# Performance work log

Measured on AMD Instinct MI355X. Metric: run time of the kernel, lower is better.

Reference implementation:

```python
"""One inference step (2 trunk layers) of a Hymba-style hybrid decoder with parallel head groups.

Each layer: x += W_out(concat[SWA-GQA+sinks | HGRN2 | retention](RMSNorm(x) @ W_in)); x += SwiGLU(RMSNorm(x)).
16 learned meta tokens are prepended to prompt sequences (positions 0..15, prompt tokens at 16..SEQ+15).

Inputs:
  x_prompt   (BATCH, SEQ, D_MODEL)
  x_sample   (DEC_BATCH, DEC_SEQ, D_MODEL)   positions PAST_LEN..PAST_LEN+DEC_SEQ-1
  cache_k    (DEPTH, DEC_BATCH, W, N_KV_A, HEAD_DIM_A)   W = min(WINDOW, PAST_LEN); last W keys (post QK-norm + rotary)
  cache_v    (DEPTH, DEC_BATCH, W, N_KV_A, HEAD_DIM_A)
  state_hgrn (DEPTH, DEC_BATCH, H_B, DK_B, DV_B)
  state_ret  (DEPTH, DEC_BATCH, H_C, DK_C, DV_C)
  followed by the weights.
Output tuple:
  (y_prompt (BATCH, SEQ, D_MODEL), y_sample (DEC_BATCH, DEC_SEQ, D_MODEL),
   new_cache_k_prompt (DEPTH, BATCH, W, N_KV_A, HEAD_DIM_A), new_cache_v_prompt (same),
   new_state_hgrn_prompt (DEPTH, BATCH, H_B, DK_B, DV_B), new_state_ret_prompt (DEPTH, BATCH, H_C, DK_C, DV_C),
   new_cache_k_sample (DEPTH, DEC_BATCH, W, N_KV_A, HEAD_DIM_A), new_cache_v_sample (same),
   new_state_hgrn_sample (DEPTH, DEC_BATCH, H_B, DK_B, DV_B), new_state_ret_sample (DEPTH, DEC_BATCH, H_C, DK_C, DV_C))
"""
import math, functools
import jax, jax.numpy as jnp
from jax import lax
import numpy as np

D_MODEL = 2048
BATCH = 2
SEQ = 4096
DEPTH = 2
DEC_BATCH = 32
DEC_SEQ = 4
PAST_LEN = 16384

N_META = 16
EPS = 1e-6
NEG_INF = -1e30
LB_FLOOR = 1e-30
WINDOW = 128
ATTN_BLOCK = 128
HEAD_DIM_A = 64
N_HEADS_A = (D_MODEL // 2) // HEAD_DIM_A
N_KV_A = 4
GROUP_A = N_HEADS_A // N_KV_A
N_ROT = HEAD_DIM_A // 4
ROPE_THETA = 500000.0
H_B = 4
DK_B = 128
DV_B = (D_MODEL // 4) // H_B
H_C = 4
DK_C = (D_MODEL // 4) // H_C
DV_C = DK_C
RET_THETA = 10000.0
CHUNK = 64
Q_A_W = N_HEADS_A * HEAD_DIM_A
KV_A_W = N_KV_A * HEAD_DIM_A
W_B = H_B * DK_B
W_C = H_C * DK_C
IN_SIZES = (Q_A_W, KV_A_W, KV_A_W, W_B, W_B, H_B * DV_B, H_B * DV_B, W_C, W_C, H_C * DV_C, H_C * DV_C)
D_IN = sum(IN_SIZES)
D_MIX = Q_A_W + H_B * DV_B + H_C * DV_C
D_FF = -(-8 * D_MODEL // (3 * 256)) * 256


def _rmsnorm(x, g):
    xf = x.astype(jnp.float32)
    y = xf * lax.rsqrt(jnp.mean(xf * xf, axis=-1, keepdims=True) + EPS)
    return (y * g.astype(jnp.float32)).astype(x.dtype)


def _rope(x, pos, n_rot, theta):
    half = n_rot // 2
    inv = theta ** (-jnp.arange(half, dtype=jnp.float32) * (2.0 / n_rot))
    ang = pos.astype(jnp.float32)[:, None] * inv[None, :]
    cos = jnp.cos(ang)[:, None, :]
    sin = jnp.sin(ang)[:, None, :]
    xf = x.astype(jnp.float32)
    x1 = xf[..., :half]
    x2 = xf[..., half:n_rot]
    parts = [x1 * cos - x2 * sin, x2 * cos + x1 * sin]
    if n_rot < x.shape[-1]:
        parts.append(xf[..., n_rot:])
    return jnp.concatenate(parts, axis=-1).astype(x.dtype)


def _lower_bounds(lb_param):
    p = jax.nn.softmax(lb_param.astype(jnp.float32), axis=0)
    return jnp.cumsum(p, axis=0) - p[0]


def _mixer_inputs(h, pos, w_in_l, qn, kn, lb):
    B, T, _ = h.shape
    idx = np.cumsum(IN_SIZES)[:-1].tolist()
    qa, ka, va, qb, fb, ib, gb, qc, kc, vc, gc = jnp.split(h @ w_in_l, idx, axis=-1)
    qa = _rope(_rmsnorm(qa.reshape(B, T, N_HEADS_A, HEAD_DIM_A), qn), pos, N_ROT, ROPE_THETA)
    ka = _rope(_rmsnorm(ka.reshape(B, T, N_KV_A, HEAD_DIM_A), kn), pos, N_ROT, ROPE_THETA)
    va = va.reshape(B, T, N_KV_A, HEAD_DIM_A)
    lbf = lb.astype(jnp.float32)
    log_lb = jnp.log(jnp.maximum(lbf, LB_FLOOR))
    logf = jnp.logaddexp(log_lb, jnp.log1p(-lbf) + jax.nn.log_sigmoid(fb.astype(jnp.float32)))
    kb = (-jnp.expm1(logf)).reshape(B, T, H_B, DK_B)
    logf = logf.reshape(B, T, H_B, DK_B)
    qb = jax.nn.silu(qb).reshape(B, T, H_B, DK_B)
    vb = ib.reshape(B, T, H_B, DV_B)
    qc = _rope(qc.reshape(B, T, H_C, DK_C), pos, DK_C, RET_THETA)
    kc = _rope(kc.reshape(B, T, H_C, DK_C), pos, DK_C, RET_THETA) * (DK_C ** -0.5)
    vc = vc.reshape(B, T, H_C, DV_C)
    return (qa, ka, va), (qb, kb, vb, logf), (qc, kc, vc), gb, gc


def _sink_attend(q, k, v, mask, sinks):
    scale = q.shape[-1] ** -0.5
    s = jnp.einsum('...qhgd,...khd->...hgqk', q.astype(jnp.float32), k.astype(jnp.float32)) * scale
    s = jnp.where(mask, s, NEG_INF)
    sk = sinks.astype(jnp.float32)[:, :, None, None]
    m = jnp.maximum(jnp.max(s, axis=-1, keepdims=True), sk)
    p = jnp.exp(s - m)
    w = p / (jnp.sum(p, axis=-1, keepdims=True) + jnp.exp(sk - m))
    return jnp.einsum('...hgqk,...khd->...qhgd', w, v.astype(jnp.float32))


def _swa_prompt(q, k, v, sinks):
    B, L, H, D = q.shape
    pad = ATTN_BLOCK - N_META
    nb = (L + pad) // ATTN_BLOCK

    def blocks(a):
        a = jnp.pad(a, ((0, 0), (pad, 0), (0, 0), (0, 0)))
        return a.reshape((B, nb, ATTN_BLOCK) + a.shape[2:])

    qb = blocks(q).reshape(B, nb, ATTN_BLOCK, N_KV_A, GROUP_A, D)
    kb = blocks(k)
    vb = blocks(v)
    kk = jnp.concatenate([jnp.concatenate([jnp.zeros_like(kb[:, :1]), kb[:, :-1]], axis=1), kb], axis=2)
    vv = jnp.concatenate([jnp.concatenate([jnp.zeros_like(vb[:, :1]), vb[:, :-1]], axis=1), vb], axis=2)
    qpos = (jnp.arange(nb * ATTN_BLOCK) - pad).reshape(nb, ATTN_BLOCK)
    kpos = jnp.concatenate([qpos - ATTN_BLOCK, qpos], axis=1)
    d = qpos[:, :, None] - kpos[:, None, :]
    mask = (kpos[:, None, :] >= 0) & (d >= 0) & (d < WINDOW)
    o = _sink_attend(qb, kk, vv, mask[:, None, None], sinks.reshape(N_KV_A, GROUP_A))
    return o.reshape(B, nb * ATTN_BLOCK, H * D)[:, pad:]


def _swa_sample(q, k, v, ck, cv, sinks):
    B, T, H, D = q.shape
    W = ck.shape[1]
    kk = jnp.concatenate([ck, k], axis=1)
    vv = jnp.concatenate([cv, v], axis=1)
    qpos = PAST_LEN + jnp.arange(T)
    kpos = jnp.concatenate([PAST_LEN - W + jnp.arange(W), qpos])
    d = qpos[:, None] - kpos[None, :]
    mask = (d >= 0) & (d < WINDOW)
    o = _sink_attend(q.reshape(B, T, N_KV_A, GROUP_A, D), kk, vv, mask, sinks.reshape(N_KV_A, GROUP_A))
    return o.reshape(B, T, H * D), kk[:, -W:], vv[:, -W:]


def _hgrn_chunk(S, q, k, v, logf):
    q, k, v, logf = (a.astype(jnp.float32) for a in (q, k, v, logf))
    L = q.shape[1]
    G = jnp.cumsum(logf, axis=1)
    inter = jnp.einsum('blhk,bhkv->blhv', q * jnp.exp(G), S)
    causal = jnp.tril(jnp.ones((L, L), bool))[None, :, :, None, None]
    diff = G[:, :, None] - G[:, None, :]
    dec = jnp.where(causal, jnp.exp(jnp.where(causal, diff, 0.0)), 0.0)
    a = jnp.sum(q[:, :, None] * k[:, None, :] * dec, axis=-1)
    intra = jnp.einsum('bqsh,bshv->bqhv', a, v)
    g_last = G[:, -1]
    S_new = jnp.exp(g_last)[..., None] * S + jnp.einsum('bshk,bshv->bhkv', k * jnp.exp(g_last[:, None] - G), v)
    return S_new, inter + intra


def _ret_chunk(lg, S, q, k, v):
    q, k, v = (a.astype(jnp.float32) for a in (q, k, v))
    L = q.shape[1]
    j = jnp.arange(L, dtype=jnp.float32)
    inter = jnp.einsum('blhk,bhkv->blhv', q, S) * jnp.exp((j + 1.0)[:, None] * lg)[None, :, :, None]
    rel = j[:, None] - j[None, :]
    causal = rel >= 0
    dec = jnp.where(causal[..., None], jnp.exp(jnp.where(causal, rel, 0.0)[..., None] * lg), 0.0)
    a = jnp.einsum('bqhk,bshk->bqsh', q, k) * dec
    intra = jnp.einsum('bqsh,bshv->bqhv', a, v)
    tail = jnp.exp((L - 1.0 - j)[:, None] * lg)
    S_new = jnp.exp(L * lg)[None, :, None, None] * S + jnp.einsum('bshk,bshv->bhkv', k * tail[None, :, :, None], v)
    return S_new, inter + intra


def _chunked(fn, S0, seqs):
    B = seqs[0].shape[0]
    S, o_head = fn(S0, *[a[:, :N_META] for a in seqs])
    rest = [a[:, N_META:] for a in seqs]
    n = rest[0].shape[1] // CHUNK
    xs = tuple(jnp.moveaxis(a.reshape((B, n, CHUNK) + a.shape[2:]), 1, 0) for a in rest)
    S, o = lax.scan(lambda s, c: fn(s, *c), S, xs)
    o = jnp.moveaxis(o, 0, 1).reshape((B, n * CHUNK) + o.shape[3:])
    return S, jnp.concatenate([o_head, o], axis=1)


def _finish(x, attn, ob, gb, oc, gc, hn, rn, w_o, nf, wg, wu, wd):
    B, T, _ = x.shape
    yb = (_rmsnorm(ob, hn) * jax.nn.silu(gb.reshape(B, T, H_B, DV_B).astype(jnp.float32))).reshape(B, T, H_B * DV_B)
    yc = (_rmsnorm(oc, rn) * jax.nn.silu(gc.reshape(B, T, H_C, DV_C).astype(jnp.float32))).reshape(B, T, H_C * DV_C)
    mix = jnp.concatenate([attn.astype(jnp.float32), yb, yc], axis=-1)
    x = x + (mix @ w_o).astype(x.dtype)
    h2 = _rmsnorm(x, nf)
    ff = (jax.nn.silu(h2 @ wg) * (h2 @ wu)) @ wd
    return x + ff.astype(x.dtype)


def setup_inputs(seed: int = 0) -> dict:
    key = jax.random.key(seed)
    ks = jax.random.split(key, 20)
    W = min(WINDOW, PAST_LEN)

    def nrm(k, shape, scale):
        return jax.random.normal(k, shape, jnp.float32) * scale

    return {
        'x_prompt': nrm(ks[0], (BATCH, SEQ, D_MODEL), 1.0),
        'x_sample': nrm(ks[1], (DEC_BATCH, DEC_SEQ, D_MODEL), 1.0),
        'cache_k': nrm(ks[2], (DEPTH, DEC_BATCH, W, N_KV_A, HEAD_DIM_A), 1.0),
        'cache_v': nrm(ks[3], (DEPTH, DEC_BATCH, W, N_KV_A, HEAD_DIM_A), 1.0),
        'state_hgrn': nrm(ks[4], (DEPTH, DEC_BATCH, H_B, DK_B, DV_B), 0.5),
        'state_ret': nrm(ks[5], (DEPTH, DEC_BATCH, H_C, DK_C, DV_C), 0.5),
        'meta_tokens': nrm(ks[6], (N_META, D_MODEL), 1.0),
        'norm_mix': 1.0 + nrm(ks[7], (DEPTH, D_MODEL), 0.02),
        'norm_ffn': 1.0 + nrm(ks[8], (DEPTH, D_MODEL), 0.02),
        'w_in': nrm(ks[9], (DEPTH, D_MODEL, D_IN), D_MODEL ** -0.5),
        'q_norm': 1.0 + nrm(ks[10], (DEPTH, HEAD_DIM_A), 0.02),
        'k_norm': 1.0 + nrm(ks[11], (DEPTH, HEAD_DIM_A), 0.02),
        'attn_sinks': nrm(ks[12], (DEPTH, N_HEADS_A), 0.5),
        'hgrn_lb': nrm(ks[13], (DEPTH, W_B), 0.5),
        'hgrn_norm': 1.0 + nrm(ks[14], (DEPTH, DV_B), 0.02),
        'ret_norm': 1.0 + nrm(ks[15], (DEPTH, DV_C), 0.02),
        'w_out': nrm(ks[16], (DEPTH, D_MIX, D_MODEL), D_MIX ** -0.5),
        'w_gate': nrm(ks[17], (DEPTH, D_MODEL, D_FF), D_MODEL ** -0.5),
        'w_up': nrm(ks[18], (DEPTH, D_MODEL, D_FF), D_MODEL ** -0.5),
        'w_down': nrm(ks[19], (DEPTH, D_FF, D_MODEL), D_FF ** -0.5),
    }


def reference(x_prompt, x_sample, cache_k, cache_v, state_hgrn, state_ret, meta_tokens, norm_mix, norm_ffn,
              w_in, q_norm, k_norm, attn_sinks, hgrn_lb, hgrn_norm, ret_norm, w_out, w_gate, w_up, w_down):
    lbs = _lower_bounds(hgrn_lb)
    lg = jnp.log1p(-jnp.exp2(-5.0 - jnp.arange(H_C, dtype=jnp.float32)))
    ret_fn = functools.partial(_ret_chunk, lg)

    B = x_prompt.shape[0]
    meta = jnp.broadcast_to(meta_tokens.astype(x_prompt.dtype)[None], (B, N_META, meta_tokens.shape[-1]))
    xp = jnp.concatenate([meta, x_prompt], axis=1)
    L = xp.shape[1]
    W_p = min(WINDOW, L)
    pos_p = jnp.arange(L)
    xs = x_sample
    pos_s = PAST_LEN + jnp.arange(xs.shape[1])

    ck_p, cv_p, sh_p, sr_p = [], [], [], []
    ck_s, cv_s, sh_s, sr_s = [], [], [], []
    for l in range(DEPTH):
        h = _rmsnorm(xp, norm_mix[l])
        (qa, ka, va), (qb, kb, vb, lf), (qc, kc, vc), gb, gc = _mixer_inputs(h, pos_p, w_in[l], q_norm[l], k_norm[l], lbs[l])
        attn = _swa_prompt(qa, ka, va, attn_sinks[l])
        sb, ob = _chunked(_hgrn_chunk, jnp.zeros((B, H_B, DK_B, DV_B), jnp.float32), (qb, kb, vb, lf))
        sc, oc = _chunked(ret_fn, jnp.zeros((B, H_C, DK_C, DV_C), jnp.float32), (qc, kc, vc))
        xp = _finish(xp, attn, ob, gb, oc, gc, hgrn_norm[l], ret_norm[l], w_out[l], norm_ffn[l], w_gate[l], w_up[l], w_down[l])
        ck_p.append(ka[:, -W_p:])
        cv_p.append(va[:, -W_p:])
        sh_p.append(sb)
        sr_p.append(sc)

        h = _rmsnorm(xs, norm_mix[l])
        (qa, ka, va), (qb, kb, vb, lf), (qc, kc, vc), gb, gc = _mixer_inputs(h, pos_s, w_in[l], q_norm[l], k_norm[l], lbs[l])
        attn, nk, nv = _swa_sample(qa, ka, va, cache_k[l], cache_v[l], attn_sinks[l])
        sb, ob = _hgrn_chunk(state_hgrn[l].astype(jnp.float32), qb, kb, vb, lf)
        sc, oc = ret_fn(state_ret[l].astype(jnp.float32), qc, kc, vc)
        xs = _finish(xs, attn, ob, gb, oc, gc, hgrn_norm[l], ret_norm[l], w_out[l], norm_ffn[l], w_gate[l], w_up[l], w_down[l])
        ck_s.append(nk)
        cv_s.append(nv)
        sh_s.append(sb)
        sr_s.append(sc)

    y_prompt = xp[:, N_META:]
    y_sample = xs
    return (y_prompt, y_sample,
            jnp.stack(ck_p), jnp.stack(cv_p), jnp.stack(sh_p), jnp.stack(sr_p),
            jnp.stack(ck_s), jnp.stack(cv_s), jnp.stack(sh_s), jnp.stack(sr_s))
```

## Files before the change

### kernel.hip

```cpp
#include <hip/hip_runtime.h>
#include <hip/hip_cooperative_groups.h>
#include <cstdio>
#include <cstdint>
#include <cmath>
namespace cg = cooperative_groups;

#define LAS __attribute__((address_space(3)))
typedef unsigned short bf16_t;
typedef short bf16x8 __attribute__((ext_vector_type(8)));
typedef float f32x4 __attribute__((ext_vector_type(4)));
typedef unsigned u32x2 __attribute__((ext_vector_type(2)));
typedef unsigned u32x4 __attribute__((ext_vector_type(4)));

constexpr int D = 2048, DIN = 5632, DFF = 5632, LP = 4112, NPROMPT = 2 * LP  , NSAMP = 128, NTOK = NPROMPT + NSAMP  , MP = 8448;
constexpr int PAST = 16384;
constexpr float EPS = 1e-6f;
constexpr int C_QA = 0, C_KA = 1024, C_VA = 1280, C_QB = 1536, C_FB = 2048, C_IB = 2560, C_GB = 3072, C_QC = 3584, C_KC = 4096, C_VC = 4608, C_GC = 5120;
constexpr size_t O_YP = 0, O_YS = 16777216, O_CKP = 17039360, O_CVP = 17170432, O_SHP = 17301504, O_SRP = 17563648, O_CKS = 17825792, O_CVS = 19922944, O_SHS = 22020096, O_SRS = 26214400;
constexpr size_t SZ_WIN = (size_t)DIN * D * 2, SZ_WOUT = (size_t)D * D * 2, SZ_WGU = (size_t)2 * DFF * D * 2, SZ_WD = (size_t)D * DFF * 2;
constexpr size_t WS_WIN = 0, WS_WOUT = WS_WIN + SZ_WIN, WS_WGU = WS_WOUT + SZ_WOUT, WS_WD = WS_WGU + SZ_WGU;
constexpr size_t WS_X = WS_WD + SZ_WD;
constexpr size_t WS_ACT = WS_X + (size_t)MP * D * 4;
constexpr size_t WS_P = WS_ACT + (size_t)MP * D * 2;
constexpr size_t WS_INTRA = WS_P + (size_t)MP * DIN * 2;
constexpr size_t WS_QI = WS_INTRA + (size_t)MP * 1024 * 4;
constexpr int NITEM = 648;
constexpr size_t WS_LS = WS_QI + (size_t)MP * 1024 * 2;
constexpr size_t WS_DEC = WS_LS + (size_t)2 * NITEM * 16384 * 4;
constexpr size_t WS_CTL = WS_DEC + (size_t)NITEM * 128 * 4;
constexpr size_t CTL_BYTES = 196608;
constexpr size_t WS_RSF_OFF = 65536;
constexpr size_t WS_HB_OFF = 42467328;
constexpr size_t WS_WIN2 = WS_CTL + CTL_BYTES, WS_WOUT2 = WS_WIN2 + SZ_WIN, WS_WD2 = WS_WOUT2 + SZ_WOUT;
constexpr size_t WS_END = WS_WD2 + SZ_WD;

constexpr int LDS_BYTES = 147456;

struct Params;
struct Params {
    const float *x_prompt, *x_sample, *cache_k, *cache_v, *state_hgrn, *state_ret, *meta, *norm_mix, *norm_ffn, *w_in, *q_norm, *k_norm, *sinks, *hgrn_lb,
        *hgrn_norm, *ret_norm, *w_out, *w_gate, *w_up, *w_down;
    float* out; unsigned char* ws;
    int ph_lo, ph_hi, dummy, li;
};

__constant__ float INV_A[8] = {1.000000000e+00f, 1.939227432e-01f, 3.760603070e-02f, 7.292664610e-03f, 1.414213562e-03f, 2.742481884e-04f, 5.318295734e-05f, 1.031338525e-05f};
__constant__ float INV_C[64] = {1.000000000e+00f, 8.659643531e-01f, 7.498942018e-01f, 6.493816376e-01f, 5.623413324e-01f, 4.869675338e-01f, 4.216965139e-01f, 3.651741147e-01f, 3.162277639e-01f, 2.738419771e-01f, 2.371373773e-01f, 2.053525001e-01f, 1.778279394e-01f, 1.539926529e-01f, 1.333521456e-01f, 1.154781953e-01f, 1.000000015e-01f, 8.659642935e-02f, 7.498942316e-02f, 6.493816525e-02f, 5.623413250e-02f, 4.869675264e-02f, 4.216964915e-02f, 3.651741147e-02f, 3.162277490e-02f, 2.738419548e-02f, 2.371373773e-02f, 2.053525113e-02f, 1.778279431e-02f, 1.539926510e-02f, 1.333521400e-02f, 1.154781971e-02f, 9.999999776e-03f, 8.659643121e-03f, 7.498942316e-03f, 6.493816152e-03f, 5.623413250e-03f, 4.869675264e-03f, 4.216964822e-03f, 3.651741194e-03f, 3.162277630e-03f, 2.738419687e-03f, 2.371373819e-03f, 2.053525066e-03f, 1.778279431e-03f, 1.539926510e-03f, 1.333521446e-03f, 1.154782018e-03f, 1.000000047e-03f, 8.659643354e-04f, 7.498941850e-04f, 6.493816036e-04f, 5.623413017e-04f, 4.869675322e-04f, 4.216965172e-04f, 3.651741135e-04f, 3.162277571e-04f, 2.738419571e-04f, 2.371373703e-04f, 2.053525095e-04f, 1.778279402e-04f, 1.539926598e-04f, 1.333521504e-04f, 1.154782003e-04f};
__constant__ float LG[4] = {-3.174869716e-02f, -1.574835740e-02f, -7.843177766e-03f, -3.913899418e-03f};

typedef const Params __attribute__((address_space(4)))* KP;

__device__ __forceinline__ unsigned pk2(float lo, float hi);
__device__ __forceinline__ unsigned f2bf(float f) { return pk2(f, 0.f) & 0xffffu; }
typedef float f32x2_t __attribute__((ext_vector_type(2)));
typedef __bf16 bf16x2_t __attribute__((ext_vector_type(2)));
__device__ __forceinline__ unsigned pk2(float lo, float hi) { const f32x2_t v = {lo, hi}; const bf16x2_t b = __builtin_convertvector(v, bf16x2_t); return __builtin_bit_cast(unsigned, b); }
__device__ __forceinline__ unsigned f2bf_sw(float f) { unsigned u = __builtin_bit_cast(unsigned, f); return (u + 0x7fffu + ((u >> 16) & 1u)) >> 16; }
__device__ __forceinline__ unsigned pk2_sw(float lo, float hi) { return f2bf_sw(lo) | (f2bf_sw(hi) << 16); }
__device__ __forceinline__ float bf_lo(unsigned u) { return __builtin_bit_cast(float, u << 16); }
__device__ __forceinline__ float bf_hi(unsigned u) { return __builtin_bit_cast(float, u & 0xffff0000u); }
__device__ __forceinline__ float wave_sum(float v) {
#pragma unroll
    for (int o = 1; o < 64; o <<= 1) v += __shfl_xor(v, o);
    return v;
}
__device__ __forceinline__ float siluf(float x) { return x * __builtin_amdgcn_rcpf(1.f + __expf(-x)); }
__device__ __forceinline__ void sincos_red(float ang, float& s, float& c) {
    const float n = rintf(ang * 0.15915494309189535f);
    float r = fmaf(-n, 6.2831854820251465f, ang);
    r = fmaf(-n, -1.7484555e-7f, r);
    s = __sinf(r); c = __cosf(r);
}
#define LDS_WAIT() asm volatile("s_waitcnt lgkmcnt(0)" ::: "memory")

namespace pg8 {
constexpr int BM = 256, BK = 64, HALF = 128, HTB = HALF * BK * 2, NXCD = 8, WGM = 8;
__host__ __device__ __forceinline__ int lds_byte(int r, int c) { const int st = (r >> 4) * 2 + (c >> 5), rr = r & 15, cc = c & 31, ob = rr * 64 + cc * 2; return st * 1024 + (ob ^ (((ob >> 9) & 1) << 5)); }
__host__ __device__ __forceinline__ void stage_rc(int b, int& R, int& C) { const int st = b / 1024, sb = b % 1024, swz = sb ^ (((sb >> 9) & 1) << 5); R = (st >> 1) * 16 + swz / 64; C = (st & 1) * 32 + (swz % 64) / 2; }
struct Unit { int pm, pn, k0, nt; };
struct Gemm { const bf16_t* A; const bf16_t* Bt; int M, N, K; };
struct StaticOrder {
    int nM, nN, nwg, G, c, ntk, nExtra;
    __device__ __forceinline__ void init(int M, int N, int K, int G_, int c_, bool tail) { nM = M / BM; nN = N / BM; ntk = K / BK; G = G_; c = c_; nExtra = 0; if (tail) { nM -= 1; nExtra = nN * (ntk / 8); } nwg = nM * nN; }
    __device__ __forceinline__ bool next(int i, Unit& u) const {
        const long L = (long)i * G + c; const bool full = L < nwg; const int ei = full ? 0 : (int)(L - nwg);
        if (!full && ei >= nExtra) return false;
        int wgid = full ? (int)L : 0; { const int q = nwg / NXCD, r = nwg % NXCD, xcd = wgid % NXCD, off = wgid / NXCD; wgid = (xcd < r ? xcd * (q + 1) : r * (q + 1) + (xcd - r) * q) + off; }
        const int nig = WGM * nN, gid = wgid / nig, fm = gid * WGM, gsz = (nM - fm) < WGM ? (nM - fm) : WGM;
        const int pmf = fm + ((wgid % nig) % gsz), pnf = (wgid % nig) / gsz;
        u.pm = full ? pmf : nM; u.pn = full ? pnf : (ei % nN); u.k0 = full ? 0 : 8 * (ei / nN); u.nt = full ? ntk : 8; return true;
    }
};
struct EpiBf16 {
    bf16_t* O; int ldc;
    __device__ __forceinline__ void operator()(const f32x4 (&acc)[2][2][4][2], const Unit& u, int wr, int wc, int fr, int fq) const {
        const int row0 = u.pm * BM + wr * 64 + fr, col0 = u.pn * BM + wc * 32 + 8 * fq;
#pragma unroll
        for (int ai = 0; ai < 2; ++ai)
#pragma unroll
            for (int m = 0; m < 4; ++m) { bf16_t* rowp = O + (size_t)(row0 + ai * HALF + m * 16) * ldc + col0;
#pragma unroll
                for (int bj = 0; bj < 2; ++bj) { const f32x4 v0 = acc[ai][bj][m][0], v1 = acc[ai][bj][m][1]; u32x4 w; w.x = pk2(v0[0], v0[1]); w.y = pk2(v0[2], v0[3]); w.z = pk2(v1[0], v1[1]); w.w = pk2(v1[2], v1[3]);
                    *(u32x4*)(rowp + bj * HALF) = w; } }
    }
};
struct EpiResid {
    float* X; float* out; int ntk; float* part; const float* in_meta; const float* in_prompt; bf16_t* hb; const float* gvec; float* rs;
    __device__ __forceinline__ void operator()(const f32x4 (&acc)[2][2][4][2], const Unit& u, int wr, int wc, int fr, int fq) const {
        const int row0 = u.pm * BM + wr * 64 + fr, col0 = u.pn * BM + wc * 32 + 8 * fq;
        if (u.nt != ntk) {
            float* pb = part + (size_t)(u.k0 >> 3) * (160 * D);
#pragma unroll
            for (int ai = 0; ai < 2; ++ai)
#pragma unroll
                for (int m = 0; m < 4; ++m) { const int r = wr * 64 + fr + ai * HALF + m * 16; float* xr = pb + (size_t)r * D + col0;
                    if (r < 160) {
#pragma unroll
                        for (int bj = 0; bj < 2; ++bj)
#pragma unroll
                            for (int n = 0; n < 2; ++n) *(f32x4*)(xr + bj * HALF + n * 4) = acc[ai][bj][m][n]; } }
            return;
        }
        f32x4 gg[2][2];
        if (hb) {
#pragma unroll
            for (int bj = 0; bj < 2; ++bj)
#pragma unroll
                for (int n = 0; n < 2; ++n) gg[bj][n] = *(const f32x4*)(gvec + col0 + bj * HALF + n * 4); }
#pragma unroll
        for (int ai = 0; ai < 2; ++ai)
#pragma unroll
            for (int m = 0; m < 4; ++m) { const int row = row0 + ai * HALF + m * 16; float* xr = X + (size_t)row * D + col0; float* orow = nullptr; const float* src = xr; float ss = 0.f;
                const int b = row / LP, t = row - b * LP;
                if (out) { if (t >= 16) orow = out + O_YP + ((size_t)(b * 4096 + t - 16)) * D + col0; }
                if (in_prompt) src = (t < 16) ? in_meta + (size_t)t * D + col0 : in_prompt + ((size_t)(b * 4096 + t - 16)) * D + col0;
#pragma unroll
                for (int bj = 0; bj < 2; ++bj) { f32x4 v[2];
#pragma unroll
                    for (int n = 0; n < 2; ++n) { v[n] = *(const f32x4*)(src + bj * HALF + n * 4) + acc[ai][bj][m][n]; *(f32x4*)(xr + bj * HALF + n * 4) = v[n]; if (orow) *(f32x4*)(orow + bj * HALF + n * 4) = v[n]; }
                    if (hb) { ss += ((v[0][0] * v[0][0] + v[0][1] * v[0][1]) + (v[0][2] * v[0][2] + v[0][3] * v[0][3])) + ((v[1][0] * v[1][0] + v[1][1] * v[1][1]) + (v[1][2] * v[1][2] + v[1][3] * v[1][3]));
                        const f32x4 h0 = v[0] * gg[bj][0], h1 = v[1] * gg[bj][1]; u32x4 hw; hw.x = pk2(h0[0], h0[1]); hw.y = pk2(h0[2], h0[3]); hw.z = pk2(h1[0], h1[1]); hw.w = pk2(h1[2], h1[3]);
                        *(u32x4*)(hb + (size_t)row * D + col0 + bj * HALF) = hw; } }
                if (hb) { ss += __shfl_xor(ss, 16); ss += __shfl_xor(ss, 32); if (fq == 0) atomicAdd(rs + row, ss); } }
    }
};
struct EpiSwiglu {
    bf16_t* U; const float* rs;
    __device__ __forceinline__ void operator()(const f32x4 (&acc)[2][2][4][2], const Unit& u, int wr, int wc, int fr, int fq) const {
        const int row0 = u.pm * BM + wr * 64 + fr, col0 = u.pn * 128 + wc * 32 + 8 * fq;
#pragma unroll
        for (int ai = 0; ai < 2; ++ai)
#pragma unroll
            for (int m = 0; m < 4; ++m) { bf16_t* rowp = U + (size_t)(row0 + ai * HALF + m * 16) * DFF + col0;
                const float r = rsqrtf(rs[row0 + ai * HALF + m * 16] * (1.f / D) + EPS);
                const f32x4 g0 = acc[ai][0][m][0] * r, u0 = acc[ai][0][m][1] * r, g1 = acc[ai][1][m][0] * r, u1 = acc[ai][1][m][1] * r; u32x4 w;
                w.x = pk2(siluf(g0[0]) * u0[0], siluf(g0[1]) * u0[1]); w.y = pk2(siluf(g0[2]) * u0[2], siluf(g0[3]) * u0[3]);
                w.z = pk2(siluf(g1[0]) * u1[0], siluf(g1[1]) * u1[1]); w.w = pk2(siluf(g1[2]) * u1[2], siluf(g1[3]) * u1[3]);
                *(u32x4*)rowp = w; }
    }
};

template <class Epi>
__device__ __forceinline__ void gemm_phase(LAS unsigned char* lds, const Gemm g, const StaticOrder& S, const Epi& E, const int tid) {
    const int wid = __builtin_amdgcn_readfirstlane(tid >> 6), lane = tid & 63, wr = wid >> 2, wc = wid & 3, fr = lane & 15, fq = lane >> 4;
    const int K = g.K;
    unsigned voffA[2];
#pragma unroll
    for (int i = 0; i < 2; ++i) { int R, C; stage_rc(tid * 16 + i * 8192, R, C); voffA[i] = (unsigned)(R * K + C) * 2u; }
    const size_t kstep = (size_t)(BK * 2);
    const size_t hstep = (size_t)HALF * K * 2;
    const size_t tstep = 2 * hstep;
    const unsigned ldsw = (unsigned)wid * 1024u;
    const int aoff = lds_byte(wr * 64 + fr, fq * 8), boff = lds_byte(wc * 32 + fr, fq * 8);
#define PG8_SA(b, h) (((b) * 2 + (h)) * HTB)
#define PG8_SB(b, h) ((4 + (b) * 2 + (h)) * HTB)
#define PG8_STAGE(bufoff, gbase, voff) do { _Pragma("unroll") for (int _i = 0; _i < 2; ++_i) \
        __builtin_amdgcn_global_load_lds((const unsigned*)((const char*)(gbase) + (voff)[_i]), (LAS unsigned*)(lds + (bufoff) + ldsw + _i * 8192), 16, 0, 0); } while (0)
#define PG8_LDA(dst, b, h) do { _Pragma("unroll") for (int m = 0; m < 4; ++m) _Pragma("unroll") for (int k = 0; k < 2; ++k) dst[m][k] = *(const LAS bf16x8*)(lds + PG8_SA(b, h) + aoff + m * 2048 + k * 1024); } while (0)
#define PG8_LDB(dst, b, h) do { _Pragma("unroll") for (int n = 0; n < 2; ++n) _Pragma("unroll") for (int k = 0; k < 2; ++k) dst[n][k] = *(const LAS bf16x8*)(lds + PG8_SB(b, h) + boff + n * 2048 + k * 1024); } while (0)
#define PG8_MMA(ai, bj, At, Bt) do { __builtin_amdgcn_s_setprio(1); _Pragma("unroll") for (int m = 0; m < 4; ++m) _Pragma("unroll") for (int n = 0; n < 2; ++n) _Pragma("unroll") for (int k = 0; k < 2; ++k) \
        acc[ai][bj][m][n] = __builtin_amdgcn_mfma_f32_16x16x32_bf16(Bt[n][k], At[m][k], acc[ai][bj][m][n], 0, 0, 0); __builtin_amdgcn_s_setprio(0); } while (0)
#define PG8_WAIT_V(n) asm volatile("s_waitcnt vmcnt(" #n ")" ::: "memory")
#define PG8_WAIT_L(n) asm volatile("s_waitcnt lgkmcnt(" #n ")" ::: "memory")
#define PG8_BAR __builtin_amdgcn_s_barrier()
#define PG8_SCHED __builtin_amdgcn_sched_barrier(0)
    Unit cur, nxt; int ui = 0;
    if (!S.next(0, cur)) return;
    f32x4 acc[2][2][4][2];
#pragma unroll
    for (int a = 0; a < 2; ++a)
#pragma unroll
        for (int b = 0; b < 2; ++b)
#pragma unroll
            for (int m = 0; m < 4; ++m)
#pragma unroll
                for (int n = 0; n < 2; ++n) acc[a][b][m][n] = (f32x4){0.f, 0.f, 0.f, 0.f};
    bf16x8 At[4][2], B0[2][2], B1[2][2];
    const char* cA = (const char*)g.A + (size_t)cur.pm * tstep + (size_t)cur.k0 * kstep; const char* cB = (const char*)g.Bt + (size_t)cur.pn * tstep + (size_t)cur.k0 * kstep;
    PG8_STAGE(PG8_SB(0, 0), cB, voffA); PG8_STAGE(PG8_SB(0, 1), cB + hstep, voffA); PG8_STAGE(PG8_SA(0, 0), cA, voffA); PG8_STAGE(PG8_SA(0, 1), cA + hstep, voffA);
    if (wr == 1) PG8_BAR;
    PG8_WAIT_V(2); PG8_BAR;
    PG8_STAGE(PG8_SB(1, 0), cB + kstep, voffA); PG8_STAGE(PG8_SA(1, 0), cA + kstep, voffA); PG8_STAGE(PG8_SB(1, 1), cB + hstep + kstep, voffA);
    PG8_WAIT_V(6); PG8_BAR;
    for (;;) {
        const bool has_next = S.next(ui + 1, nxt);
        const char* nA = has_next ? (const char*)g.A + (size_t)nxt.pm * tstep + (size_t)nxt.k0 * kstep : cA; const char* nB = has_next ? (const char*)g.Bt + (size_t)nxt.pn * tstep + (size_t)nxt.k0 * kstep : cB;
        const int nt = cur.nt;
        for (int t = 0; t < nt; t += 2) {
            const bool last = (t == nt - 2);
            const char* a1 = cA + (size_t)(t + 1) * kstep;
            const char* a2 = last ? nA : cA + (size_t)(t + 2) * kstep; const char* b2 = last ? nB : cB + (size_t)(t + 2) * kstep;
            const char* a3 = a2 + kstep; const char* b3 = b2 + kstep;
            PG8_LDB(B0, 0, 0); PG8_LDB(B1, 0, 1); PG8_SCHED; PG8_LDA(At, 0, 0); PG8_STAGE(PG8_SA(1, 1), a1 + hstep, voffA);
            PG8_WAIT_V(8); PG8_WAIT_L(0); PG8_BAR; PG8_MMA(0, 0, At, B0); PG8_MMA(0, 1, At, B1); PG8_BAR; PG8_SCHED;
            PG8_LDA(At, 0, 1); PG8_STAGE(PG8_SB(0, 0), b2, voffA); PG8_STAGE(PG8_SB(0, 1), b2 + hstep, voffA); PG8_STAGE(PG8_SA(0, 0), a2, voffA);
            PG8_WAIT_V(8); PG8_WAIT_L(0); PG8_BAR; PG8_MMA(1, 0, At, B0); PG8_MMA(1, 1, At, B1); PG8_BAR; PG8_SCHED;
            PG8_LDB(B0, 1, 0); PG8_LDB(B1, 1, 1); PG8_SCHED; PG8_LDA(At, 1, 0); PG8_STAGE(PG8_SA(0, 1), a2 + hstep, voffA);
            PG8_WAIT_V(8); PG8_WAIT_L(0); PG8_BAR; PG8_MMA(0, 0, At, B0); PG8_MMA(0, 1, At, B1); PG8_BAR; PG8_SCHED;
            PG8_LDA(At, 1, 1); PG8_STAGE(PG8_SB(1, 0), b3, voffA); PG8_STAGE(PG8_SB(1, 1), b3 + hstep, voffA); PG8_STAGE(PG8_SA(1, 0), a3, voffA);
            PG8_WAIT_V(8); PG8_WAIT_L(0); PG8_BAR; PG8_MMA(1, 0, At, B0); PG8_MMA(1, 1, At, B1); PG8_BAR; PG8_SCHED;
        }
        if (wr == 0) PG8_BAR;
        E(acc, cur, wr, wc, fr, fq);
        if (!has_next) break;
#pragma unroll
        for (int a = 0; a < 2; ++a)
#pragma unroll
            for (int b = 0; b < 2; ++b)
#pragma unroll
                for (int m = 0; m < 4; ++m)
#pragma unroll
                    for (int n = 0; n < 2; ++n) acc[a][b][m][n] = (f32x4){0.f, 0.f, 0.f, 0.f};
        cur = nxt; cA = nA; cB = nB; ++ui;
        if (wr == 1) PG8_BAR;
    }
    PG8_WAIT_V(0);
    PG8_BAR;
#undef PG8_SA
#undef PG8_SB
#undef PG8_STAGE
#undef PG8_LDA
#undef PG8_LDB
#undef PG8_MMA
#undef PG8_WAIT_V
#undef PG8_WAIT_L
#undef PG8_BAR
#undef PG8_SCHED
}
}

__device__ __forceinline__ void transpose_item(const float* W, int K, int N, bf16_t* WT, int mode, LAS float* scr, int item, int lane) {
    const int nblk = N / 64, kb = item / nblk, nb = item - kb * nblk, k0 = 64 * kb, n0 = 64 * nb;
    const int lr = lane >> 4, lc = (lane & 15) * 4;
    f32x4 v[16];
#pragma unroll
    for (int i = 0; i < 16; ++i) v[i] = *(const f32x4*)(W + (size_t)(k0 + 4 * i + lr) * N + n0 + lc);
#pragma unroll
    for (int i = 0; i < 16; ++i) { LAS float* d = scr + (4 * i + lr) * 65 + lc; d[0] = v[i][0]; d[1] = v[i][1]; d[2] = v[i][2]; d[3] = v[i][3]; }
    LDS_WAIT();
    const int c = lane & 7;
#pragma unroll
    for (int j = 0; j < 8; ++j) { const int n = (lane >> 3) + 8 * j; const LAS float* s = scr + (8 * c) * 65 + n;
        u32x4 o; o.x = pk2(s[0 * 65], s[1 * 65]); o.y = pk2(s[2 * 65], s[3 * 65]); o.z = pk2(s[4 * 65], s[5 * 65]); o.w = pk2(s[6 * 65], s[7 * 65]);
        const int nn = n0 + n;
        const int orow = (mode == 0) ? nn
                       : (mode == 3) ? ((nn & ~31) + 16 * ((nn & 7) >> 2) + 4 * ((nn & 31) >> 3) + (nn & 3))
                       : (256 * (nn >> 7) + 128 * ((nn & 7) >> 2) + 32 * ((nn & 127) >> 5) + 16 * (mode - 1) + 4 * ((nn & 31) >> 3) + (nn & 3));
        *(u32x4*)(WT + (size_t)orow * K + k0 + 8 * c) = o; }
    LDS_WAIT();
}
__device__ __forceinline__ void norm_row(const float* xrow, const float* g, bf16_t* orow, float* xcopy, int lane, const float* part, int nparts, float* rs_out = nullptr) {
    f32x4 v[8]; float s = 0.f;
#pragma unroll
    for (int j = 0; j < 8; ++j) v[j] = xrow ? ((const f32x4*)xrow)[lane + 64 * j] : (f32x4){0.f, 0.f, 0.f, 0.f};
    for (int kp = 0; kp + 3 < nparts; kp += 4) {
        f32x4 t[4][8];
#pragma unroll
        for (int q = 0; q < 4; ++q)
#pragma unroll
            for (int j = 0; j < 8; ++j) t[q][j] = ((const f32x4*)(part + (size_t)(kp + q) * (160 * D)))[lane + 64 * j];
#pragma unroll
        for (int q = 0; q < 4; ++q)
#pragma unroll
            for (int j = 0; j < 8; ++j) v[j] = v[j] + t[q][j]; }
    for (int kp = nparts & ~3; kp < nparts; ++kp) {
#pragma unroll
        for (int j = 0; j < 8; ++j) v[j] = v[j] + ((const f32x4*)(part + (size_t)kp * (160 * D)))[lane + 64 * j]; }
#pragma unroll
    for (int j = 0; j < 8; ++j) s += (v[j][0] * v[j][0] + v[j][1] * v[j][1]) + (v[j][2] * v[j][2] + v[j][3] * v[j][3]);
    const float tot = wave_sum(s); const float r = rs_out ? 1.f : rsqrtf(tot * (1.f / D) + EPS);
    if (rs_out && lane == 0) *rs_out = tot;
#pragma unroll
    for (int j = 0; j < 8; ++j) { const f32x4 gg = ((const f32x4*)g)[lane + 64 * j]; u32x2 w; w.x = pk2(v[j][0] * r * gg[0], v[j][1] * r * gg[1]); w.y = pk2(v[j][2] * r * gg[2], v[j][3] * r * gg[3]);
        ((u32x2*)orow)[lane + 64 * j] = w; if (xcopy) ((f32x4*)xcopy)[lane + 64 * j] = v[j]; }
}

__device__ __forceinline__ void norm_row2(const float* x0, const float* x1, const float* g, bf16_t* o0, bf16_t* o1, float* c0, float* c1, int lane) {
    f32x4 a[8], b[8]; float s0 = 0.f, s1 = 0.f;
#pragma unroll
    for (int j = 0; j < 8; ++j) a[j] = x0 ? ((const f32x4*)x0)[lane + 64 * j] : (f32x4){0.f, 0.f, 0.f, 0.f};
#pragma unroll
    for (int j = 0; j < 8; ++j) b[j] = x1 ? ((const f32x4*)x1)[lane + 64 * j] : (f32x4){0.f, 0.f, 0.f, 0.f};
#pragma unroll
    for (int j = 0; j < 8; ++j) { s0 += (a[j][0] * a[j][0] + a[j][1] * a[j][1]) + (a[j][2] * a[j][2] + a[j][3] * a[j][3]); s1 += (b[j][0] * b[j][0] + b[j][1] * b[j][1]) + (b[j][2] * b[j][2] + b[j][3] * b[j][3]); }
    const float r0 = rsqrtf(wave_sum(s0) * (1.f / D) + EPS), r1 = rsqrtf(wave_sum(s1) * (1.f / D) + EPS);
#pragma unroll
    for (int j = 0; j < 8; ++j) { const f32x4 gg = ((const f32x4*)g)[lane + 64 * j]; u32x2 w;
        w.x = pk2(a[j][0] * r0 * gg[0], a[j][1] * r0 * gg[1]); w.y = pk2(a[j][2] * r0 * gg[2], a[j][3] * r0 * gg[3]); ((u32x2*)o0)[lane + 64 * j] = w; if (c0) ((f32x4*)c0)[lane + 64 * j] = a[j];
        w.x = pk2(b[j][0] * r1 * gg[0], b[j][1] * r1 * gg[1]); w.y = pk2(b[j][2] * r1 * gg[2], b[j][3] * r1 * gg[3]); ((u32x2*)o1)[lane + 64 * j] = w; if (c1) ((f32x4*)c1)[lane + 64 * j] = b[j]; }
}

__device__ __forceinline__ bf16x8 frag(const LAS bf16_t* base, int row0, int ld, int k0, int fr, int fq) { return *(const LAS bf16x8*)(base + (row0 + fr) * ld + k0 + fq * 8); }
typedef short v4i16_t __attribute__((ext_vector_type(4)));
__device__ __forceinline__ bf16x8 frag_tr(const LAS bf16_t* base, int ld, int k0, int n0, int lane) {
    const LAS bf16_t* a = base + (k0 + (lane >> 4) * 8 + ((lane >> 2) & 3)) * ld + n0 + 4 * (lane & 3);
    const v4i16_t lo = __builtin_amdgcn_ds_read_tr16_b64_v4i16((LAS v4i16_t*)a), hi = __builtin_amdgcn_ds_read_tr16_b64_v4i16((LAS v4i16_t*)(a + 4 * ld));
    return (bf16x8){lo[0], lo[1], lo[2], lo[3], hi[0], hi[1], hi[2], hi[3]};
}
#define MFMA16(a, b, c) __builtin_amdgcn_mfma_f32_16x16x32_bf16((a), (b), (c), 0, 0, 0)

__device__ __forceinline__ void attn_item(KP p, int l, int it, LAS unsigned char* lds, int tid) {
    const int lane = tid & 63, w = tid >> 6, fr = lane & 15, fq = lane >> 4;
    LAS bf16_t* Qs = (LAS bf16_t*)lds;
    LAS bf16_t* Ks = (LAS bf16_t*)(lds + 36864);
    LAS bf16_t* Vt = (LAS bf16_t*)(lds + 64512);
    LAS float* CS = (LAS float*)(lds + 92160);
    const bf16_t* P = (const bf16_t*)(p->ws + WS_P);
    bf16_t* MIX = (bf16_t*)(p->ws + WS_ACT);
    const bool samp = it >= 520;
    int b, hkv, q0pos, nq, rowq0;
    if (!samp) { b = it / 260; const int rem = it - b * 260; hkv = rem / 65; const int ch = rem - hkv * 65; q0pos = ch ? 16 + 64 * (ch - 1) : 0; nq = ch ? 64 : 16; rowq0 = b * LP + q0pos; }
    else { const int s = it - 520; b = s >> 2; hkv = s & 3; q0pos = PAST; nq = 4; rowq0 = NPROMPT + b * 4; }
    const int sub = tid & 15, r16 = tid >> 4;
    const f32x4 kn = *(const f32x4*)(p->k_norm + l * 64 + sub * 4), qn = *(const f32x4*)(p->q_norm + l * 64 + sub * 4);
    f32x4 kv[6], vv[6]; u32x2 qraw[8];
    if (!samp) {
#pragma unroll
        for (int ps = 0; ps < 6; ++ps) { const int pos = q0pos - 128 + ps * 32 + r16; const bf16_t* pr = P + (size_t)(b * LP + (pos < 0 ? 0 : pos)) * DIN + hkv * 64 + sub * 4;
            const u32x2 a = *(const u32x2*)(pr + C_KA), c = *(const u32x2*)(pr + C_VA);
            kv[ps] = (f32x4){bf_lo(a.x), bf_hi(a.x), bf_lo(a.y), bf_hi(a.y)}; vv[ps] = (f32x4){bf_lo(c.x), bf_hi(c.x), bf_lo(c.y), bf_hi(c.y)};
            if (pos < 0) { kv[ps] = (f32x4){0.f, 0.f, 0.f, 0.f}; vv[ps] = (f32x4){0.f, 0.f, 0.f, 0.f}; } }
    } else {
#pragma unroll
        for (int ps = 0; ps < 4; ++ps) { const int j = ps * 32 + r16; const size_t o = ((size_t)((l * 32 + b) * 128 + j)) * 256 + hkv * 64 + sub * 4; kv[ps] = *(const f32x4*)(p->cache_k + o); vv[ps] = *(const f32x4*)(p->cache_v + o); }
        { kv[4] = (f32x4){0.f, 0.f, 0.f, 0.f}; vv[4] = kv[4]; kv[5] = kv[4]; vv[5] = kv[4];
          if (r16 < 4) { const bf16_t* pr = P + (size_t)(NPROMPT + b * 4 + r16) * DIN + hkv * 64 + sub * 4; const u32x2 a = *(const u32x2*)(pr + C_KA), c = *(const u32x2*)(pr + C_VA);
              kv[4] = (f32x4){bf_lo(a.x), bf_hi(a.x), bf_lo(a.y), bf_hi(a.y)}; vv[4] = (f32x4){bf_lo(c.x), bf_hi(c.x), bf_lo(c.y), bf_hi(c.y)}; } }
    }
#pragma unroll
    for (int ps = 0; ps < 8; ++ps) { const int rowl = ps * 32 + r16, g = rowl >> 6, t = rowl & 63; qraw[ps] = (u32x2){0u, 0u};
        if (t < nq) qraw[ps] = *(const u32x2*)(P + (size_t)(rowq0 + t) * DIN + C_QA + (hkv * 4 + g) * 64 + sub * 4); }
#pragma unroll
    for (int r = 0; r < 3; ++r) { const int e = tid + r * 512; const int pos = q0pos - 128 + (e >> 3); float s, c; sincos_red((float)pos * INV_A[e & 7], s, c); CS[2 * e] = c; CS[2 * e + 1] = s; }
    __syncthreads();
#pragma unroll
    for (int ps = 0; ps < 6; ++ps) {
        const int j = ps * 32 + r16; const int pos = q0pos - 128 + j;
        const bool proc = samp ? (j >= 128 && j < 132) : (pos >= 0);
        f32x4 k4 = kv[ps]; const f32x4 v4 = vv[ps];
        float ss = (k4[0] * k4[0] + k4[1] * k4[1]) + (k4[2] * k4[2] + k4[3] * k4[3]);
        ss += __shfl_xor(ss, 1); ss += __shfl_xor(ss, 2); ss += __shfl_xor(ss, 4); ss += __shfl_xor(ss, 8);
        if (proc) { const float r = rsqrtf(ss * (1.f / 64.f) + EPS); k4 = k4 * r * kn; }
        f32x4 pt; pt[0] = __shfl_xor(k4[0], 2); pt[1] = __shfl_xor(k4[1], 2); pt[2] = __shfl_xor(k4[2], 2); pt[3] = __shfl_xor(k4[3], 2);
        { const LAS f32x4* cs = (const LAS f32x4*)(CS + (j * 8 + (sub & 1) * 4) * 2); const f32x4 c01 = cs[0], c23 = cs[1];
          const float cc[4] = {c01[0], c01[2], c23[0], c23[2]}, sn[4] = {c01[1], c01[3], c23[1], c23[3]};
          if (proc && sub < 4) {
#pragma unroll
              for (int e = 0; e < 4; ++e) k4[e] = (sub < 2) ? (k4[e] * cc[e] - pt[e] * sn[e]) : (k4[e] * cc[e] + pt[e] * sn[e]); } }
        u32x2 kw; kw.x = pk2(k4[0], k4[1]); kw.y = pk2(k4[2], k4[3]); *(LAS u32x2*)(Ks + j * 72 + sub * 4) = kw;
        { u32x2 vw; vw.x = pk2(v4[0], v4[1]); vw.y = pk2(v4[2], v4[3]); *(LAS u32x2*)(Vt + j * 72 + sub * 4) = vw; }
        if (!samp) { if (j >= 128 && pos >= LP - 128) { const size_t o = ((size_t)((l * 2 + b) * 128 + pos - (LP - 128))) * 256 + hkv * 64 + sub * 4; *(f32x4*)(p->out + O_CKP + o) = k4; *(f32x4*)(p->out + O_CVP + o) = v4; } }
        else if (j >= 4 && j < 132) { const size_t o = ((size_t)((l * 32 + b) * 128 + j - 4)) * 256 + hkv * 64 + sub * 4; *(f32x4*)(p->out + O_CKS + o) = k4; *(f32x4*)(p->out + O_CVS + o) = v4; }
    }
#pragma unroll
    for (int ps = 0; ps < 8; ++ps) {
        const int rowl = ps * 32 + r16, t = rowl & 63;
        f32x4 q4 = (f32x4){bf_lo(qraw[ps].x), bf_hi(qraw[ps].x), bf_lo(qraw[ps].y), bf_hi(qraw[ps].y)};
        float ss = (q4[0] * q4[0] + q4[1] * q4[1]) + (q4[2] * q4[2] + q4[3] * q4[3]);
        ss += __shfl_xor(ss, 1); ss += __shfl_xor(ss, 2); ss += __shfl_xor(ss, 4); ss += __shfl_xor(ss, 8);
        { const float r = rsqrtf(ss * (1.f / 64.f) + EPS); q4 = q4 * r * qn; }
        f32x4 pt; pt[0] = __shfl_xor(q4[0], 2); pt[1] = __shfl_xor(q4[1], 2); pt[2] = __shfl_xor(q4[2], 2); pt[3] = __shfl_xor(q4[3], 2);
        { const LAS f32x4* cs = (const LAS f32x4*)(CS + ((128 + t) * 8 + (sub & 1) * 4) * 2); const f32x4 c01 = cs[0], c23 = cs[1];
          const float cc[4] = {c01[0], c01[2], c23[0], c23[2]}, sn[4] = {c01[1], c01[3], c23[1], c23[3]};
          if (sub < 4) {
#pragma unroll
              for (int e = 0; e < 4; ++e) q4[e] = (sub < 2) ? (q4[e] * cc[e] - pt[e] * sn[e]) : (q4[e] * cc[e] + pt[e] * sn[e]); } }
        q4 = q4 * 0.125f;
        u32x2 qw; qw.x = pk2(q4[0], q4[1]); qw.y = pk2(q4[2], q4[3]); *(LAS u32x2*)(Qs + rowl * 72 + sub * 4) = qw;
    }
    __syncthreads();
    const int tb = (w & 1) * 32, g = w >> 1, hq = hkv * 4 + g;
    const float sk = p->sinks[l * 16 + hq];
    const int jlo = samp ? 0 : (128 - q0pos);
#pragma unroll 1
    for (int mt = 0; mt < 2; ++mt) {
        if (tb + mt * 16 >= nq) continue;
        const int rb = w * 32 + mt * 16;
        const bf16x8 qb0 = frag(Qs, rb, 72, 0, fr, fq), qb1 = frag(Qs, rb, 72, 32, fr, fq);
        f32x4 sacc[12];
        const int T0 = tb + mt * 16, n0 = T0 >> 4;
        const bool early = jlo > 0;
#pragma unroll
        for (int nt = 0; nt < 12; ++nt) { f32x4 z = {0.f, 0.f, 0.f, 0.f};
            if (nt >= n0 && nt <= n0 + 8) { z = MFMA16(frag(Ks, nt * 16, 72, 0, fr, fq), qb0, z); z = MFMA16(frag(Ks, nt * 16, 72, 32, fr, fq), qb1, z); }
            sacc[nt] = z; }
        const int t = T0 + fr; const int lo = (t + 1 > jlo) ? t + 1 : jlo; const unsigned span = (unsigned)(t + 128 - lo);
        float mx = -1e30f;
#pragma unroll
        for (int nt = 0; nt < 12; ++nt) { if (nt >= n0 && nt <= n0 + 8) {
#pragma unroll
                for (int i = 0; i < 4; ++i) { float sv = sacc[nt][i];
                    if (early || nt == n0 || nt == n0 + 8) { const int j = nt * 16 + 4 * fq + i; sv = ((unsigned)(j - lo) <= span) ? sv : -1e30f; sacc[nt][i] = sv; }
                    mx = fmaxf(mx, sv); } } }
        mx = fmaxf(mx, __shfl_xor(mx, 16)); mx = fmaxf(mx, __shfl_xor(mx, 32));
        mx = fmaxf(mx, sk); float sum = 0.f;
#pragma unroll
        for (int nt = 0; nt < 12; ++nt) { if (nt >= n0 && nt <= n0 + 8) {
#pragma unroll
                for (int i = 0; i < 4; ++i) { const float e = __expf(sacc[nt][i] - mx); sacc[nt][i] = e; sum += e; } } }
        sum += __shfl_xor(sum, 16); sum += __shfl_xor(sum, 32);
        const float inv = __builtin_amdgcn_rcpf(sum + __expf(sk - mx));
        f32x4 oacc[4];
#pragma unroll
        for (int dt = 0; dt < 4; ++dt) oacc[dt] = (f32x4){0.f, 0.f, 0.f, 0.f};
#pragma unroll
        for (int m = 0; m < 6; ++m) {
            if (2 * m + 1 >= n0 && 2 * m <= n0 + 8) {
                const f32x4 pa = sacc[2 * m] * inv, pc = sacc[2 * m + 1] * inv;
                const u32x4 pw = {pk2(pa[0], pa[1]), pk2(pa[2], pa[3]), pk2(pc[0], pc[1]), pk2(pc[2], pc[3])};
                const bf16x8 pb = __builtin_bit_cast(bf16x8, pw);
                const LAS bf16_t* va = Vt + (32 * m + fq * 4 + ((lane >> 2) & 3)) * 72 + 8 * (lane & 3);
#pragma unroll
                for (int dt = 0; dt < 4; ++dt) { const int co = 32 * (dt >> 1) + 4 * (dt & 1); const v4i16_t vl = __builtin_amdgcn_ds_read_tr16_b64_v4i16((LAS v4i16_t*)(va + co)), vh = __builtin_amdgcn_ds_read_tr16_b64_v4i16((LAS v4i16_t*)(va + 16 * 72 + co));
                    oacc[dt] = MFMA16(((bf16x8){vl[0], vl[1], vl[2], vl[3], vh[0], vh[1], vh[2], vh[3]}), pb, oacc[dt]); } } }
        if (t < nq) {
#pragma unroll
            for (int e = 0; e < 2; ++e) { const f32x4 o0 = oacc[2 * e], o1 = oacc[2 * e + 1]; u32x4 ow; ow.x = pk2(o0[0], o0[1]); ow.y = pk2(o0[2], o0[3]); ow.z = pk2(o1[0], o1[1]); ow.w = pk2(o1[2], o1[3]);
                *(u32x4*)(MIX + (size_t)(rowq0 + t) * D + hq * 64 + 32 * e + 8 * fq) = ow; } }
    }
    __syncthreads();
}

__device__ __forceinline__ void chunk_item(KP p, int l, int mx, int it, LAS unsigned char* lds, int tid) {
    const int lane = tid & 63, w = tid >> 6, fr = lane & 15, fq = lane >> 4;
    LAS float* G = (LAS float*)lds;
    LAS bf16_t* Qt = (LAS bf16_t*)(lds + 32768);
    LAS bf16_t* Kt = (LAS bf16_t*)(lds + 50176);
    LAS bf16_t* Vt = (LAS bf16_t*)(lds + 67584);
    LAS bf16_t* Kst = (LAS bf16_t*)(lds + 86016);
    LAS bf16_t* As = (LAS bf16_t*)(lds + 104448);
    LAS float* TOT = (LAS float*)(lds + 113664);
    const bf16_t* P = (const bf16_t*)(p->ws + WS_P);
    float* INTRA = (float*)(p->ws + WS_INTRA); bf16_t* QI = (bf16_t*)(p->ws + WS_QI); float* LS = (float*)(p->ws + WS_LS); float* DEC = (float*)(p->ws + WS_DEC);
    const bool samp = it >= 520;
    int h, nq, rowbase, pos0;
    if (!samp) { const int seq = it / 65, c = it - seq * 65; const int b = seq >> 2; h = seq & 3; const int q0 = c ? 16 + 64 * (c - 1) : 0; nq = c ? 64 : 16; rowbase = b * LP + q0; pos0 = q0; }
    else { const int s = it - 520; const int b = s >> 2; h = s & 3; nq = 4; rowbase = NPROMPT + b * 4; pos0 = PAST; }
    const int c4 = (tid & 31) * 4, tr = tid >> 5;
    const float lgh = LG[h];
    if (mx == 0) {
        u32x2 rf[4], rq[4], ri[4];
#pragma unroll
        for (int ps = 0; ps < 4; ++ps) { const int t = ps * 16 + tr; rf[ps] = (u32x2){0u, 0u}; rq[ps] = rf[ps]; ri[ps] = rf[ps];
            if (t < nq) { const bf16_t* pr = P + (size_t)(rowbase + t) * DIN + h * 128 + c4; rf[ps] = *(const u32x2*)(pr + C_FB); rq[ps] = *(const u32x2*)(pr + C_QB); ri[ps] = *(const u32x2*)(pr + C_IB); } }
        float lbv[4];
#pragma unroll
        for (int e = 0; e < 4; ++e) { float v = 0.f; if (l == 1) { const float a0 = p->hgrn_lb[h * 128 + c4 + e], a1 = p->hgrn_lb[512 + h * 128 + c4 + e]; v = 1.f / (1.f + expf(a0 - a1)); } lbv[e] = v; }
        f32x4 lf[4], kk[4];
#pragma unroll
        for (int ps = 0; ps < 4; ++ps) { const int t = ps * 16 + tr; lf[ps] = (f32x4){0.f, 0.f, 0.f, 0.f}; kk[ps] = lf[ps];
            if (t < nq) { const float z[4] = {bf_lo(rf[ps].x), bf_hi(rf[ps].x), bf_lo(rf[ps].y), bf_hi(rf[ps].y)};
#pragma unroll
                for (int e = 0; e < 4; ++e) { const float ez = __expf(-fabsf(z[e])), rc = __builtin_amdgcn_rcpf(1.f + ez); const float sp = (z[e] >= 0.f) ? rc : ez * rc, sm = (z[e] >= 0.f) ? ez * rc : rc;
                    const float om = 1.f - lbv[e]; lf[ps][e] = __logf(fmaxf(lbv[e], 1e-30f) + om * sp); kk[ps][e] = om * sm; } }
            *(LAS f32x4*)(G + t * 128 + c4) = lf[ps]; }
        __syncthreads();
        { const int seg = tid >> 7, k = tid & 127; float r[16]; float run = 0.f;
#pragma unroll
          for (int i = 0; i < 16; ++i) { run += G[(seg * 16 + i) * 128 + k]; r[i] = run; }
          TOT[seg * 128 + k] = run;
          __syncthreads();
          float off = 0.f;
#pragma unroll
          for (int s2 = 0; s2 < 3; ++s2) off += (s2 < seg) ? TOT[s2 * 128 + k] : 0.f;
#pragma unroll
          for (int i = 0; i < 16; ++i) G[(seg * 16 + i) * 128 + k] = r[i] + off; }
        __syncthreads();
        const f32x4 gm = *(const LAS f32x4*)(G + 31 * 128 + c4), gl = *(const LAS f32x4*)(G + 63 * 128 + c4);
        const f32x4 egm = {__expf(gm[0]), __expf(gm[1]), __expf(gm[2]), __expf(gm[3])}, eglm = {__expf(gl[0] - gm[0]), __expf(gl[1] - gm[1]), __expf(gl[2] - gm[2]), __expf(gl[3] - gm[3])};
#pragma unroll
        for (int ps = 0; ps < 4; ++ps) { const int t = ps * 16 + tr; const bool valid = t < nq;
            const float zq[4] = {bf_lo(rq[ps].x), bf_hi(rq[ps].x), bf_lo(rq[ps].y), bf_hi(rq[ps].y)}; const u32x2 iv = ri[ps];
            const f32x4 gg = *(const LAS f32x4*)(G + t * 128 + c4);
            float qt[4], kt[4], qi[4], ks4[4];
#pragma unroll
            for (int e = 0; e < 4; ++e) { const float kv = kk[ps][e]; const float q = valid ? siluf(zq[e]) : 0.f;
                const float dg = fminf(fmaxf(gg[e] - gm[e], -80.f), 80.f); const float ep = __expf(dg), en = __builtin_amdgcn_rcpf(ep);
                qt[e] = q * ep; kt[e] = kv * en; qi[e] = qt[e] * egm[e];
                ks4[e] = kt[e] * eglm[e]; }
            u32x2 w2; w2.x = pk2(qt[0], qt[1]); w2.y = pk2(qt[2], qt[3]); *(LAS u32x2*)(Qt + t * 136 + c4) = w2;
            w2.x = pk2(kt[0], kt[1]); w2.y = pk2(kt[2], kt[3]); *(LAS u32x2*)(Kt + t * 136 + c4) = w2;
            w2.x = pk2(ks4[0], ks4[1]); w2.y = pk2(ks4[2], ks4[3]); *(LAS u32x2*)(Kst + t * 136 + c4) = w2;
            *(LAS u32x2*)(Vt + t * 136 + c4) = iv;
            if (valid) { w2.x = pk2(qi[0], qi[1]); w2.y = pk2(qi[2], qi[3]); *(u32x2*)(QI + (size_t)(rowbase + t) * 1024 + h * 128 + c4) = w2; }
            if (t == 63) *(f32x4*)(DEC + (size_t)it * 128 + c4) = (f32x4){__expf(gl[0]), __expf(gl[1]), __expf(gl[2]), __expf(gl[3])}; }
    } else {
        const int i2 = (tid & 31) * 2;
        unsigned ra[4], rb[4], rc[4], rd[4]; u32x2 ri[4];
#pragma unroll
        for (int ps = 0; ps < 4; ++ps) { const int t = ps * 16 + tr; ra[ps] = 0u; rb[ps] = 0u; rc[ps] = 0u; rd[ps] = 0u; ri[ps] = (u32x2){0u, 0u};
            if (t < nq) { const bf16_t* pr = P + (size_t)(rowbase + t) * DIN + h * 128; ra[ps] = *(const unsigned*)(pr + C_QC + i2); rb[ps] = *(const unsigned*)(pr + C_QC + 64 + i2); rc[ps] = *(const unsigned*)(pr + C_KC + i2); rd[ps] = *(const unsigned*)(pr + C_KC + 64 + i2);
                ri[ps] = *(const u32x2*)(pr + C_VC + c4); } }
#pragma unroll
        for (int ps = 0; ps < 4; ++ps) { const int t = ps * 16 + tr; const bool valid = t < nq;
            const float q1[2] = {bf_lo(ra[ps]), bf_hi(ra[ps])}, q2[2] = {bf_lo(rb[ps]), bf_hi(rb[ps])}, k1[2] = {bf_lo(rc[ps]), bf_hi(rc[ps])}, k2[2] = {bf_lo(rd[ps]), bf_hi(rd[ps])}; const u32x2 iv = ri[ps];
            const float tail = valid ? __expf(lgh * (float)(nq - 1 - t)) : 0.f;
            float qa[2], qb[2], ka[2], kb[2];
#pragma unroll
            for (int e = 0; e < 2; ++e) { float s, c; sincos_red((float)(pos0 + t) * INV_C[i2 + e], s, c);
                qa[e] = q1[e] * c - q2[e] * s; qb[e] = q2[e] * c + q1[e] * s; ka[e] = (k1[e] * c - k2[e] * s) * 0.08838834764831845f; kb[e] = (k2[e] * c + k1[e] * s) * 0.08838834764831845f;
                }
            const unsigned qlo = pk2(qa[0], qa[1]), qhi = pk2(qb[0], qb[1]);
            *(LAS unsigned*)(Qt + t * 136 + i2) = qlo; *(LAS unsigned*)(Qt + t * 136 + 64 + i2) = qhi;
            *(LAS unsigned*)(Kt + t * 136 + i2) = pk2(ka[0], ka[1]); *(LAS unsigned*)(Kt + t * 136 + 64 + i2) = pk2(kb[0], kb[1]);
            *(LAS unsigned*)(Kst + t * 136 + i2) = pk2(ka[0] * tail, ka[1] * tail); *(LAS unsigned*)(Kst + t * 136 + 64 + i2) = pk2(kb[0] * tail, kb[1] * tail);
            *(LAS u32x2*)(Vt + t * 136 + c4) = iv;
            if (valid) { bf16_t* qr = QI + (size_t)(rowbase + t) * 1024 + 512 + h * 128; *(unsigned*)(qr + i2) = qlo; *(unsigned*)(qr + 64 + i2) = qhi; } }
    }
    __syncthreads();
    const int colo = mx * 512 + h * 128;
    if ((w >> 1) * 16 < nq) { const int qt = w >> 1, vh = w & 1, q = qt * 16 + fr;
      f32x4 at[4];
#pragma unroll
      for (int st = 0; st < 4; ++st) { f32x4 z = {0.f, 0.f, 0.f, 0.f};
          if (st <= qt) {
#pragma unroll
              for (int ks = 0; ks < 4; ++ks) z = MFMA16(frag(Kt, st * 16, 136, ks * 32, fr, fq), frag(Qt, qt * 16, 136, ks * 32, fr, fq), z);
#pragma unroll
              for (int i = 0; i < 4; ++i) { const int sI = st * 16 + 4 * fq + i; float v = (sI <= q) ? z[i] : 0.f; if (mx == 1) v *= __expf(lgh * (float)((sI <= q) ? (q - sI) : 0)); z[i] = v; } }
          at[st] = z; }
#pragma unroll
      for (int e = 0; e < 2; ++e) { const int vp = vh * 2 + e; f32x4 acc0 = {0.f, 0.f, 0.f, 0.f}, acc1 = {0.f, 0.f, 0.f, 0.f};
#pragma unroll
          for (int m = 0; m < 2; ++m) { if (2 * m <= qt) {
                  const u32x4 pw = {pk2(at[2 * m][0], at[2 * m][1]), pk2(at[2 * m][2], at[2 * m][3]), pk2(at[2 * m + 1][0], at[2 * m + 1][1]), pk2(at[2 * m + 1][2], at[2 * m + 1][3])};
                  const bf16x8 pb = __builtin_bit_cast(bf16x8, pw);
                  const LAS bf16_t* va = Vt + (32 * m + fq * 4 + ((lane >> 2) & 3)) * 136 + 32 * vp + 8 * (lane & 3);
                  const v4i16_t l0 = __builtin_amdgcn_ds_read_tr16_b64_v4i16((LAS v4i16_t*)va), h0 = __builtin_amdgcn_ds_read_tr16_b64_v4i16((LAS v4i16_t*)(va + 16 * 136));
                  const v4i16_t l1 = __builtin_amdgcn_ds_read_tr16_b64_v4i16((LAS v4i16_t*)(va + 4)), h1 = __builtin_amdgcn_ds_read_tr16_b64_v4i16((LAS v4i16_t*)(va + 16 * 136 + 4));
                  acc0 = MFMA16(((bf16x8){l0[0], l0[1], l0[2], l0[3], h0[0], h0[1], h0[2], h0[3]}), pb, acc0);
                  acc1 = MFMA16(((bf16x8){l1[0], l1[1], l1[2], l1[3], h1[0], h1[1], h1[2], h1[3]}), pb, acc1); } }
          if (q < nq) { u32x4 iw; iw.x = pk2(acc0[0], acc0[1]); iw.y = pk2(acc0[2], acc0[3]); iw.z = pk2(acc1[0], acc1[1]); iw.w = pk2(acc1[2], acc1[3]);
              *(u32x4*)((bf16_t*)INTRA + (size_t)(rowbase + q) * 1024 + colo + 32 * vp + 8 * fq) = iw; } } }
    bf16_t* ls = (bf16_t*)LS + ((size_t)mx * NITEM + it) * 16384;
#pragma unroll
    for (int vp = 0; vp < 4; ++vp) { f32x4 acc0 = {0.f, 0.f, 0.f, 0.f}, acc1 = {0.f, 0.f, 0.f, 0.f};
#pragma unroll
        for (int ks = 0; ks < 2; ++ks) { const bf16x8 kf = frag_tr(Kst, 136, ks * 32, w * 16, lane);
            const LAS bf16_t* va = Vt + (ks * 32 + (lane >> 4) * 8 + ((lane >> 2) & 3)) * 136 + 32 * vp + 8 * (lane & 3);
            const v4i16_t l0 = __builtin_amdgcn_ds_read_tr16_b64_v4i16((LAS v4i16_t*)va), h0 = __builtin_amdgcn_ds_read_tr16_b64_v4i16((LAS v4i16_t*)(va + 4 * 136));
            const v4i16_t l1 = __builtin_amdgcn_ds_read_tr16_b64_v4i16((LAS v4i16_t*)(va + 4)), h1 = __builtin_amdgcn_ds_read_tr16_b64_v4i16((LAS v4i16_t*)(va + 4 * 136 + 4));
            acc0 = MFMA16(((bf16x8){l0[0], l0[1], l0[2], l0[3], h0[0], h0[1], h0[2], h0[3]}), kf, acc0);
            acc1 = MFMA16(((bf16x8){l1[0], l1[1], l1[2], l1[3], h1[0], h1[1], h1[2], h1[3]}), kf, acc1); }
        u32x4 lw; lw.x = pk2(acc0[0], acc0[1]); lw.y = pk2(acc0[2], acc0[3]); lw.z = pk2(acc1[0], acc1[1]); lw.w = pk2(acc1[2], acc1[3]);
        *(u32x4*)(ls + (w * 16 + fr) * 128 + 32 * vp + 8 * fq) = lw; }
    __syncthreads();
}

__device__ __forceinline__ void finish_item(KP p, int l, int mx, int it, LAS unsigned char* lds, int tid) {
    const int lane = tid & 63, w = tid >> 6, fr = lane & 15, fq = lane >> 4;
    LAS bf16_t* St = (LAS bf16_t*)lds;
    LAS bf16_t* Qi = (LAS bf16_t*)(lds + 34816);
    LAS float* Ob = (LAS float*)(lds + 52224);
    const bf16_t* P = (const bf16_t*)(p->ws + WS_P);
    const float* INTRA = (const float*)(p->ws + WS_INTRA); const bf16_t* QI = (const bf16_t*)(p->ws + WS_QI); const float* LS = (const float*)(p->ws + WS_LS);
    bf16_t* MIX = (bf16_t*)(p->ws + WS_ACT);
    const bool samp = it >= 520;
    int h, nq, rowbase; const float* S = nullptr; const bf16_t* Sb = nullptr;
    if (!samp) { const int seq = it / 65, c = it - seq * 65; const int b = seq >> 2; h = seq & 3; const int q0 = c ? 16 + 64 * (c - 1) : 0; nq = c ? 64 : 16; rowbase = b * LP + q0;
        if (c) Sb = (const bf16_t*)LS + ((size_t)mx * NITEM + it - 1) * 16384; }
    else { const int s = it - 520; const int b = s >> 2; h = s & 3; nq = 4; rowbase = NPROMPT + b * 4; S = (mx ? p->state_ret : p->state_hgrn) + ((size_t)((l * 32 + b) * 4 + h)) * 16384; }
    const int colo = mx * 512 + h * 128;
    const int v4 = (tid & 31) * 4, kr = tid >> 5;
    u32x2 sw[8]; u32x4 qv[2]; f32x4 iv[4]; u32x4 g0 = {0u, 0u, 0u, 0u}, g1 = {0u, 0u, 0u, 0u};
#pragma unroll
    for (int ps = 0; ps < 8; ++ps) { sw[ps] = (u32x2){0u, 0u};
        if (Sb) sw[ps] = *(const u32x2*)(Sb + (ps * 16 + kr) * 128 + v4);
        else if (S) { const f32x4 f = *(const f32x4*)(S + (ps * 16 + kr) * 128 + v4); sw[ps].x = pk2(f[0], f[1]); sw[ps].y = pk2(f[2], f[3]); } }
#pragma unroll
    for (int r = 0; r < 2; ++r) { const int idx = tid + r * 512, t = idx >> 4, ch = idx & 15; qv[r] = (u32x4){0u, 0u, 0u, 0u}; if (t < nq) qv[r] = *(const u32x4*)(QI + (size_t)(rowbase + t) * 1024 + colo + ch * 8); }
#pragma unroll
    for (int tt = 0; tt < 4; ++tt) { const int t = tt * 16 + fr; iv[tt] = (f32x4){0.f, 0.f, 0.f, 0.f}; if (t < nq) { const u32x2 u = *(const u32x2*)((const bf16_t*)INTRA + (size_t)(rowbase + t) * 1024 + colo + w * 16 + 4 * fq); iv[tt] = (f32x4){bf_lo(u.x), bf_hi(u.x), bf_lo(u.y), bf_hi(u.y)}; } }
    const int t8 = tid >> 3, part = tid & 7;
    if (t8 < nq) { const bf16_t* gp = P + (size_t)(rowbase + t8) * DIN + (mx ? C_GC : C_GB) + h * 128 + part * 16; g0 = *(const u32x4*)gp; g1 = *(const u32x4*)(gp + 8); }
#pragma unroll
    for (int ps = 0; ps < 8; ++ps) { const int k = ps * 16 + kr; *(LAS u32x2*)(St + k * 136 + v4) = sw[ps]; }
#pragma unroll
    for (int r = 0; r < 2; ++r) { const int idx = tid + r * 512, t = idx >> 4, ch = idx & 15; *(LAS u32x4*)(Qi + t * 136 + ch * 8) = qv[r]; }
    __syncthreads();
    const float lgh = LG[h];
#pragma unroll
    for (int tt = 0; tt < 4; ++tt) { f32x4 acc = {0.f, 0.f, 0.f, 0.f};
#pragma unroll
        for (int ks = 0; ks < 4; ++ks) acc = MFMA16(frag_tr(St, 136, ks * 32, w * 16, lane), frag(Qi, tt * 16, 136, ks * 32, fr, fq), acc);
        const int t = tt * 16 + fr;
        if (mx == 1) acc = acc * __expf(lgh * (float)(t + 1));
        acc = acc + iv[tt];
        *(LAS f32x4*)(Ob + t * 132 + w * 16 + 4 * fq) = acc; }
    __syncthreads();
    { const int t = t8; const LAS float* orow = Ob + t * 132 + part * 16; float o[16]; float ss = 0.f;
#pragma unroll
      for (int j = 0; j < 4; ++j) { const f32x4 v = *(const LAS f32x4*)(orow + 4 * j); o[4 * j] = v[0]; o[4 * j + 1] = v[1]; o[4 * j + 2] = v[2]; o[4 * j + 3] = v[3]; ss += (v[0] * v[0] + v[1] * v[1]) + (v[2] * v[2] + v[3] * v[3]); }
      ss += __shfl_xor(ss, 1); ss += __shfl_xor(ss, 2); ss += __shfl_xor(ss, 4);
      if (t < nq) { const float r = rsqrtf(ss * (1.f / 128.f) + EPS); const float* nw = (mx ? p->ret_norm : p->hgrn_norm) + l * 128 + part * 16;
          const unsigned gw[8] = {g0.x, g0.y, g0.z, g0.w, g1.x, g1.y, g1.z, g1.w}; unsigned ow[8];
#pragma unroll
          for (int j = 0; j < 8; ++j) { const float a = o[2 * j] * r * nw[2 * j] * siluf(bf_lo(gw[j])), b2 = o[2 * j + 1] * r * nw[2 * j + 1] * siluf(bf_hi(gw[j])); ow[j] = pk2(a, b2); }
          bf16_t* mp = MIX + (size_t)(rowbase + t) * D + 1024 + colo + part * 16;
          *(u32x4*)mp = (u32x4){ow[0], ow[1], ow[2], ow[3]}; *(u32x4*)(mp + 8) = (u32x4){ow[4], ow[5], ow[6], ow[7]}; } }
    __syncthreads();
}

__device__ __forceinline__ void scan_phase(KP p, int l, int tid) {
    bf16_t* LS = (bf16_t*)(p->ws + WS_LS); const float* DEC = (const float*)(p->ws + WS_DEC);
#define LDB4(ptr) ({ const u32x2 _u = *(const u32x2*)(ptr); (f32x4){bf_lo(_u.x), bf_hi(_u.x), bf_lo(_u.y), bf_hi(_u.y)}; })
    const int gid = blockIdx.x * 512 + tid, gsz = gridDim.x * 512;
    for (int idx = gid; idx < 131072; idx += gsz) { const int mx = idx >> 16, seq = (idx >> 13) & 7, e2 = idx & 8191, k = e2 >> 6, h = seq & 3, b = seq >> 2;
        float s0 = 0.f, s1 = 0.f; bf16_t* base = LS + ((size_t)mx * NITEM + seq * 65) * 16384 + e2 * 2; const float* dp = DEC + (size_t)(seq * 65) * 128 + k;
        const float d16 = __expf(LG[h] * 16.f), d64 = __expf(LG[h] * 64.f);
        unsigned ls[13], ln[13]; float dd[13], dn[13];
#pragma unroll
        for (int j = 0; j < 13; ++j) { ls[j] = *(const unsigned*)(base + (size_t)j * 16384); dd[j] = mx ? (j ? d64 : d16) : dp[j * 128]; }
#pragma unroll 1
        for (int g5 = 0; g5 < 5; ++g5) {
            if (g5 < 4) {
#pragma unroll
                for (int j = 0; j < 13; ++j) { const int c = (g5 + 1) * 13 + j; ln[j] = *(const unsigned*)(base + (size_t)c * 16384); dn[j] = mx ? d64 : dp[c * 128]; } }
#pragma unroll
            for (int j = 0; j < 13; ++j) { const int c = g5 * 13 + j; s0 = s0 * dd[j] + bf_lo(ls[j]); s1 = s1 * dd[j] + bf_hi(ls[j]); *(unsigned*)(base + (size_t)c * 16384) = pk2(s0, s1); }
#pragma unroll
            for (int j = 0; j < 13; ++j) { ls[j] = ln[j]; dd[j] = dn[j]; }
        }
        float* o = p->out + (mx ? O_SRP : O_SHP) + ((size_t)((l * 2 + b) * 4 + h)) * 16384 + e2 * 2; o[0] = s0; o[1] = s1; }
    for (int idx = gid; idx < 2 * 128 * 4096; idx += gsz) { const int mx = idx >> 19, s_ = (idx >> 12) & 127, e4 = idx & 4095, k = e4 >> 5, b = s_ >> 2, h = s_ & 3, it = 520 + s_;
        const size_t so = ((size_t)((l * 32 + b) * 4 + h)) * 16384 + e4 * 4;
        const f32x4 s0 = *(const f32x4*)((mx ? p->state_ret : p->state_hgrn) + so); const f32x4 ls = LDB4(LS + ((size_t)mx * NITEM + it) * 16384 + e4 * 4);
        const float d = mx ? __expf(LG[h] * 4.f) : DEC[(size_t)it * 128 + k];
        *(f32x4*)(p->out + (mx ? O_SRS : O_SHS) + so) = s0 * d + ls; }
#undef LDB4
}

#define XB_TMO      128
#define XB_XCNT(j)  (256  + 64 * (j))
#define XB_XSUB(j)  (1280 + 64 * (j))
#define XB_XGEN(j)  (2304 + 64 * (j))
#define XB_TOP      3328
#define XB_TOPGEN   3392
#define XCD_BAR_WORDS 3456
#define XB_SPIN_CAP (1u << 18)
__device__ __forceinline__ unsigned xb_ld(unsigned* p)              { return __hip_atomic_load(p, __ATOMIC_RELAXED, __HIP_MEMORY_SCOPE_AGENT); }
__device__ __forceinline__ unsigned xb_add(unsigned* p, unsigned v) { return __hip_atomic_fetch_add(p, v, __ATOMIC_RELAXED, __HIP_MEMORY_SCOPE_AGENT); }
__device__ __forceinline__ unsigned xb_xcc_id() { return (unsigned)__builtin_amdgcn_s_getreg((3 << 11) | 20) & 0xFu; }
#define XB_SPIN(cond, bar) do { unsigned _sp = 0; while (cond) { __builtin_amdgcn_s_sleep(1); \
    if ((++_sp & 255u) == 0u) { if (xb_ld(&(bar)[XB_TMO])) break; if (_sp > XB_SPIN_CAP) { atomicAdd(&(bar)[XB_TMO], 1u); break; } } } } while (0)
struct XcdBarrier { unsigned* bar; unsigned x; volatile LAS unsigned* st; };
__device__ __forceinline__ XcdBarrier xcd_barrier_post(unsigned* bar, volatile LAS unsigned* st) {
    XcdBarrier b; b.bar = bar; b.x = xb_xcc_id(); b.st = st;
    if (threadIdx.x == 0) (void)xb_add(&bar[XB_XCNT(b.x)], 1u);
    return b;
}
__device__ __forceinline__ void xcd_barrier_complete(unsigned* bar, unsigned x, unsigned& nloc, unsigned& nx) {
    const unsigned G = gridDim.x * gridDim.y * gridDim.z;
    unsigned sum, cnt, mine, sp = 0u;
    for (;;) {
        sum = 0u; cnt = 0u; mine = 0u;
#pragma unroll
        for (unsigned j = 0; j < 16; ++j) { const unsigned c = xb_ld(&bar[XB_XCNT(j)]); sum += c; cnt += (c > 0u) ? 1u : 0u; mine = (j == x) ? c : mine; }
        if (sum == G) break;
        __builtin_amdgcn_s_sleep(1);
        if ((++sp & 255u) == 0u) { if (xb_ld(&bar[XB_TMO])) break; if (sp > XB_SPIN_CAP) { atomicAdd(&bar[XB_TMO], 1u); break; } }
    }
    nloc = mine > 0u ? mine : 1u; nx = cnt > 0u ? cnt : 1u;
}
__device__ __forceinline__ void xcd_barrier(const XcdBarrier& b, const int tid) {
    asm volatile("s_waitcnt vmcnt(0)" ::: "memory");
    __syncthreads();
    if (tid == 0) {
        unsigned* bar = b.bar;
        __builtin_amdgcn_s_waitcnt(0);
        unsigned nloc = b.st[0], nx = b.st[1];
        if (nloc == 0u) { xcd_barrier_complete(bar, b.x, nloc, nx); b.st[0] = nloc; b.st[1] = nx; }
        const unsigned old = xb_add(&bar[XB_XSUB(b.x)], 1u);
        const unsigned gen = old / nloc;
        if (old + 1u == (gen + 1u) * nloc) {
            __builtin_amdgcn_fence(__ATOMIC_RELEASE, "agent");
            asm volatile("s_waitcnt vmcnt(0)" ::: "memory");
            const unsigned og = xb_add(&bar[XB_TOP], 1u);
            const unsigned tg = og / nx;
            if (og + 1u == (tg + 1u) * nx) xb_add(&bar[XB_TOPGEN], 1u);
            else XB_SPIN(xb_ld(&bar[XB_TOPGEN]) == tg, bar);
            __builtin_amdgcn_fence(__ATOMIC_ACQUIRE, "agent");
            xb_add(&bar[XB_XGEN(b.x)], 1u);
            asm volatile("s_waitcnt vmcnt(0)" ::: "memory");
        } else {
            XB_SPIN(xb_ld(&bar[XB_XGEN(b.x)]) == gen, bar);
            __builtin_amdgcn_fence(__ATOMIC_ACQUIRE, "agent");
            asm volatile("s_waitcnt vmcnt(0)" ::: "memory");
        }
    }
    __syncthreads();
}

__global__ void __launch_bounds__(512, 2) hymba_fwd(Params p_arg) {
    KP p = (KP)__builtin_amdgcn_kernarg_segment_ptr();
    extern __shared__ __attribute__((aligned(16))) unsigned char lds_raw[];
    LAS unsigned char* lds = (LAS unsigned char*)lds_raw;
    cg::grid_group grid = cg::this_grid();
    volatile LAS unsigned* bst = (volatile LAS unsigned*)(lds + 147392);
    if (threadIdx.x < 2) bst[threadIdx.x] = 0u;
    const int wave_s = __builtin_amdgcn_readfirstlane(threadIdx.x >> 6);
    __syncthreads();
    const XcdBarrier xbar = xcd_barrier_post((unsigned*)(p->ws + WS_CTL) + p->li * XCD_BAR_WORDS, bst);
    const int G = gridDim.x, bx = blockIdx.x;
    const int ph_lo = p->ph_lo, ph_hi = p->ph_hi;
    if (ph_lo < 0) grid.sync();
    KP p0 = p;
#pragma unroll 1
    for (int ph = ph_lo; ph < ph_hi; ++ph) {
        KP p = p0; asm volatile("" : "+s"(p));
        const int l = ph / 9, kind = ph - l * 9;
        int tid = wave_s * 64 + (int)__builtin_amdgcn_mbcnt_hi(~0u, __builtin_amdgcn_mbcnt_lo(~0u, 0u)); asm volatile("" : "+v"(tid));
        const int lane = tid & 63, wave = __builtin_amdgcn_readfirstlane(tid >> 6);
        unsigned char* wsb = p->ws; asm volatile("" : "+s"(wsb));
        bf16_t* WT_IN = (bf16_t*)(wsb + (l ? WS_WIN2 : WS_WIN)); bf16_t* WT_OUT = (bf16_t*)(wsb + (l ? WS_WOUT2 : WS_WOUT)); bf16_t* WT_GU = (bf16_t*)(wsb + WS_WGU); bf16_t* WT_D = (bf16_t*)(wsb + (l ? WS_WD2 : WS_WD));
        const int remG1 = (33 * 22) % G, remG3 = (33 * 44) % G;
        float* X = (float*)(wsb + WS_X); bf16_t* ACT = (bf16_t*)(wsb + WS_ACT); bf16_t* Pb = (bf16_t*)(wsb + WS_P);
        if (ph == 18) {
            const int gid = bx * 512 + tid, gsz = G * 512;
            for (int idx = gid; idx < 160 * 512; idx += gsz) { const int row = 8192 + (idx >> 9), c4 = (idx & 511) * 4; f32x4 v = *(const f32x4*)(X + (size_t)row * D + c4);
                f32x4 t[11];
#pragma unroll
                for (int kp = 0; kp < 11; ++kp) t[kp] = *(const f32x4*)((const float*)(wsb + WS_LS) + ((size_t)kp * 160 + (row - 8192)) * D + c4);
#pragma unroll
                for (int kp = 0; kp < 11; ++kp) v = v + t[kp];
                float* o = (row < NPROMPT) ? p->out + O_YP + ((size_t)(4096 + row - LP - 16)) * D + c4 : p->out + O_YS + (size_t)(row - NPROMPT) * D + c4; *(f32x4*)o = v; }
        } else if (kind == 0) {
            LAS float* scr = (LAS float*)(lds + wave * 18432);
            const int gw = bx * 8 + wave, NGW = G * 8;
            constexpr int I_IN = 32 * 88, I_OUT = 32 * 32, I_G = 32 * 88, I_D = 88 * 32, NIT = I_IN + I_OUT + 2 * I_G + I_D;
            const bool skip_i = (l == 1) && remG1 != 0, skip_od = (l == 1) && remG3 != 0, skip_g = (l == 1) && G > 88, skip_d0 = (l == 0) && G > 32;
            for (int it = gw; it < NIT; it += NGW) { int r = it;
                if (r < I_IN) { if (!skip_i) transpose_item(p->w_in + (size_t)l * D * DIN, D, DIN, WT_IN, 3, scr, r, lane); continue; } r -= I_IN;
                if (r < I_OUT) { if (!skip_od) transpose_item(p->w_out + (size_t)l * D * D, D, D, WT_OUT, 3, scr, r, lane); continue; } r -= I_OUT;
                if (r < I_G) { if (!skip_g) transpose_item(p->w_gate + (size_t)l * D * DFF, D, DFF, WT_GU, 1, scr, r, lane); continue; } r -= I_G;
                if (r < I_G) { transpose_item(p->w_up + (size_t)l * D * DFF, D, DFF, WT_GU, 2, scr, r, lane); continue; } r -= I_G;
                if (!skip_od && !skip_d0) transpose_item(p->w_down + (size_t)l * DFF * D, DFF, D, WT_D, 3, scr, r, lane); }
#define SRC_ROW(m) ((l == 0) ? (((m) < NPROMPT) ? ((((m) % LP) < 16) ? p->meta + (size_t)((m) % LP) * D : p->x_prompt + ((size_t)((m) / LP) * 4096 + ((m) % LP) - 16) * D) : (((m) < NTOK) ? p->x_sample + (size_t)((m) - NPROMPT) * D : (const float*)nullptr)) : (const float*)(X + (size_t)(m) * D))
            for (int m = gw; m + NGW < 8192 + NGW && m < 8192; m += 2 * NGW) { const int m1 = m + NGW;
                if (m1 < 8192) norm_row2(SRC_ROW(m), SRC_ROW(m1), p->norm_mix + l * D, ACT + (size_t)m * D, ACT + (size_t)m1 * D, nullptr, nullptr, lane);
                else norm_row(SRC_ROW(m), p->norm_mix + l * D, ACT + (size_t)m * D, nullptr, lane, nullptr, 0); }
            for (int m = 8192 + gw; m < MP; m += NGW) { const float* src = SRC_ROW(m); float* xc = (l == 0) ? X + (size_t)m * D : nullptr;
                const bool tl = (l == 1) && m < NTOK;
                norm_row(src, p->norm_mix + l * D, ACT + (size_t)m * D, tl ? X + (size_t)m * D : xc, lane, (const float*)(wsb + WS_LS) + (size_t)(tl ? m - 8192 : 0) * D, tl ? 11 : 0); }
#undef SRC_ROW
        } else if (kind == 1) {
            pg8::Gemm g{ACT, WT_IN, MP, DIN, D}; pg8::StaticOrder S; S.init(MP, DIN, D, G, bx, false); pg8::EpiBf16 E{Pb, DIN};
#ifndef NO_G1
            pg8::gemm_phase<pg8::EpiBf16>(lds, g, S, E, tid);
#endif
            if (l == 0 && remG1 != 0 && bx >= remG1) {
                LAS float* scr = (LAS float*)(lds + wave * 18432);
                for (int it = (bx - remG1) * 8 + wave; it < 32 * 88; it += (G - remG1) * 8) transpose_item(p->w_in + (size_t)D * DIN, D, DIN, (bf16_t*)(wsb + WS_WIN2), 3, scr, it, lane); }
        } else if (kind == 2) {
#ifndef NO_ATTN
#pragma unroll 1
            for (int it = bx; it < NITEM; it += G) attn_item(p, l, it, lds, tid);
#endif
#ifndef NO_CHUNK
#pragma unroll 1
            for (int it = (bx + G - (136 % G)) % G; it < NITEM; it += G) chunk_item(p, l, 0, it, lds, tid);
#pragma unroll 1
            for (int it = (bx + 2 * G - (272 % G)) % G; it < NITEM; it += G) chunk_item(p, l, 1, it, lds, tid);
#endif
        } else if (kind == 3) {
#ifndef NO_SCAN
            scan_phase(p, l, tid);
#endif
        } else if (kind == 4) {
#ifndef NO_FIN
#pragma unroll 1
            for (int it = bx; it < 2 * NITEM; it += G) { if (it < NITEM) finish_item(p, l, 0, it, lds, tid); else finish_item(p, l, 1, it - NITEM, lds, tid); }
#endif
        } else if (kind == 5 || kind == 8) {
            const int Kd = kind == 5 ? D : DFF;
            pg8::Gemm g{kind == 5 ? ACT : Pb, kind == 5 ? WT_OUT : WT_D, MP, D, Kd}; pg8::StaticOrder S; S.init(MP, D, Kd, G, bx, true);
            pg8::EpiResid E{p->dummy ? (float*)(wsb + WS_LS) + (size_t)16 * 160 * D : X, (kind == 8 && l == 1) ? p->out : nullptr, Kd / 64, (float*)(wsb + WS_LS), p->meta, (kind == 5 && l == 0 && !p->dummy) ? p->x_prompt : nullptr,
                               (kind == 5) ? (bf16_t*)(wsb + WS_LS + WS_HB_OFF) : nullptr, p->norm_ffn + l * D, (float*)(wsb + WS_CTL + WS_RSF_OFF) + (size_t)l * MP};
#ifndef NO_G24
            pg8::gemm_phase<pg8::EpiResid>(lds, g, S, E, tid);
#endif
            if (kind == 5 && l == 0 && G > 32 && bx >= 32) {
                LAS float* scr = (LAS float*)(lds + wave * 18432);
                for (int it = (bx - 32) * 8 + wave; it < 88 * 32; it += (G - 32) * 8) transpose_item(p->w_down, DFF, D, (bf16_t*)(wsb + WS_WD), 3, scr, it, lane); }
            if (kind == 8 && l == 0 && G > 88 && bx >= 88) {
                LAS float* scr = (LAS float*)(lds + wave * 18432);
                for (int it = (bx - 88) * 8 + wave; it < 32 * 88; it += (G - 88) * 8) transpose_item(p->w_gate + (size_t)D * DFF, D, DFF, WT_GU, 1, scr, it, lane); }
        } else if (kind == 6) {
            const int gw = bx * 8 + wave, NGW = G * 8;
            bf16_t* HB = (bf16_t*)(wsb + WS_LS + WS_HB_OFF); float* RSF = (float*)(wsb + WS_CTL + WS_RSF_OFF) + (size_t)l * MP;
            for (int m = 8192 + gw; m < MP; m += NGW) { const bool tl = m < NTOK;
                norm_row(tl ? X + (size_t)m * D : nullptr, p->norm_ffn + l * D, HB + (size_t)m * D, tl ? X + (size_t)m * D : nullptr, lane, (const float*)(wsb + WS_LS) + (size_t)(tl ? m - 8192 : 0) * D, tl ? 4 : 0, RSF + m); }
        } else {
            pg8::Gemm g{(const bf16_t*)(wsb + WS_LS + WS_HB_OFF), WT_GU, MP, 2 * DFF, D}; pg8::StaticOrder S; S.init(MP, 2 * DFF, D, G, bx, false); pg8::EpiSwiglu E{Pb, (const float*)(wsb + WS_CTL + WS_RSF_OFF) + (size_t)l * MP};
#ifndef NO_G3
            pg8::gemm_phase<pg8::EpiSwiglu>(lds, g, S, E, tid);
#endif
            if (l == 0 && remG3 != 0 && bx >= remG3) {
                LAS float* scr = (LAS float*)(lds + wave * 18432);
                for (int it = (bx - remG3) * 8 + wave; it < 32 * 32 + 88 * 32; it += (G - remG3) * 8) {
                    if (it < 32 * 32) transpose_item(p->w_out + (size_t)D * D, D, D, (bf16_t*)(wsb + WS_WOUT2), 3, scr, it, lane);
                    else transpose_item(p->w_down + (size_t)DFF * D, DFF, D, (bf16_t*)(wsb + WS_WD2), 3, scr, it - 32 * 32, lane); } }
        }
        if (ph + 1 < ph_hi) xcd_barrier(xbar, tid);
    }
}

extern "C" void kernel_launch(void* const* d_in, const int* in_sizes, int n_in, void* d_out, int out_size, void* d_ws, size_t ws_size, hipStream_t stream) {
    static int grid = 0;
    if (grid == 0) {
        int dev = 0, cus = 0, per_cu = 0;
        hipGetDevice(&dev); hipDeviceGetAttribute(&cus, hipDeviceAttributeMultiprocessorCount, dev);
        hipFuncSetAttribute((const void*)hymba_fwd, hipFuncAttributeMaxDynamicSharedMemorySize, LDS_BYTES);
        hipOccupancyMaxActiveBlocksPerMultiprocessor(&per_cu, (const void*)hymba_fwd, 512, LDS_BYTES);
        if (per_cu < 1) { fprintf(stderr, "occupancy query says %d blocks/CU\n", per_cu); per_cu = 1; }
        if (per_cu > 1) per_cu = 1;
        grid = cus * per_cu;
        if (ws_size < WS_END) fprintf(stderr, "workspace too small: %zu < %zu\n", ws_size, (size_t)WS_END);
    }
    if (hipMemsetAsync((char*)d_ws + WS_CTL, 0, CTL_BYTES, stream) != hipSuccess) { fprintf(stderr, "memset failed\n"); return; }
    Params p{};
    const float** pp = (const float**)&p;
    for (int i = 0; i < 20; ++i) pp[i] = (const float*)d_in[i];
    p.out = (float*)d_out; p.ws = (unsigned char*)d_ws;
#ifdef REP_PH
    { const int cuts[4][3] = {{0, REP_PH + 1, 0}, {REP_PH, REP_PH + 1, 1}, {REP_PH + 1, 19, 0}};
      for (int i = 0; i < 3; ++i) { p.ph_lo = cuts[i][0]; p.ph_hi = cuts[i][1]; p.dummy = cuts[i][2]; p.li = i; void* args[] = {&p};
        hipError_t e = hipLaunchCooperativeKernel((const void*)hymba_fwd, dim3(grid), dim3(512), args, LDS_BYTES, stream);
        if (e != hipSuccess) { fprintf(stderr, "launch failed: %s\n", hipGetErrorString(e)); break; } } }
#else
    p.ph_lo = 0; p.ph_hi = 19; void* args[] = {&p};
    hipError_t e = hipLaunchCooperativeKernel((const void*)hymba_fwd, dim3(grid), dim3(512), args, LDS_BYTES, stream);
    if (e != hipSuccess) fprintf(stderr, "cooperative launch failed: %s (grid %d)\n", hipGetErrorString(e), grid);
#endif
}
```

Measured before the change: 1.979 ms.

## Prefetch chunk/finish inputs, use global address space, revert fused FFN-norm epilogue

Prefetches the next work item's raw inputs for the chunk and finish phases into registers while the current item computes, so global-load latency overlaps with compute. Pointers are cast to the global address space so the compiler emits global rather than flat loads and stores, and __syncthreads is replaced with an explicit lgkmcnt wait plus s_barrier. It also removes the RMSNorm fusion from the out-projection residual epilogue: the FFN norm goes back to a separate row-norm pass writing ACT, and SwiGLU no longer rescales by a row sum. Epilogue column mapping and transpose modes change too, which risks layout mismatches.

New measurement: 1.955 ms. No clear change (-1.2%).

```diff
diff --git a/kernel.hip b/kernel.hip
--- a/kernel.hip
+++ b/kernel.hip
@@ -28,9 +28,7 @@
 constexpr size_t WS_LS = WS_QI + (size_t)MP * 1024 * 2;
 constexpr size_t WS_DEC = WS_LS + (size_t)2 * NITEM * 16384 * 4;
 constexpr size_t WS_CTL = WS_DEC + (size_t)NITEM * 128 * 4;
-constexpr size_t CTL_BYTES = 196608;
-constexpr size_t WS_RSF_OFF = 65536;
-constexpr size_t WS_HB_OFF = 42467328;
+constexpr size_t CTL_BYTES = 65536;
 constexpr size_t WS_WIN2 = WS_CTL + CTL_BYTES, WS_WOUT2 = WS_WIN2 + SZ_WIN, WS_WD2 = WS_WOUT2 + SZ_WOUT;
 constexpr size_t WS_END = WS_WD2 + SZ_WD;
 
@@ -49,6 +47,8 @@
 __constant__ float LG[4] = {-3.174869716e-02f, -1.574835740e-02f, -7.843177766e-03f, -3.913899418e-03f};
 
 typedef const Params __attribute__((address_space(4)))* KP;
+
+template <class T> __device__ __forceinline__ T* as_global(T* q) { return (T*)(__attribute__((address_space(1))) T*)(unsigned long long)q; }
 
 __device__ __forceinline__ unsigned pk2(float lo, float hi);
 __device__ __forceinline__ unsigned f2bf(float f) { return pk2(f, 0.f) & 0xffffu; }
@@ -72,6 +72,7 @@
     s = __sinf(r); c = __cosf(r);
 }
 #define LDS_WAIT() asm volatile("s_waitcnt lgkmcnt(0)" ::: "memory")
+#define LDS_SYNC() do { asm volatile("s_waitcnt lgkmcnt(0)" ::: "memory"); __builtin_amdgcn_s_barrier(); asm volatile("" ::: "memory"); } while (0)
 
 namespace pg8 {
 constexpr int BM = 256, BK = 64, HALF = 128, HTB = HALF * BK * 2, NXCD = 8, WGM = 8;
@@ -105,9 +106,9 @@
     }
 };
 struct EpiResid {
-    float* X; float* out; int ntk; float* part; const float* in_meta; const float* in_prompt; bf16_t* hb; const float* gvec; float* rs;
+    float* X; float* out; int ntk; float* part; const float* in_meta; const float* in_prompt;
     __device__ __forceinline__ void operator()(const f32x4 (&acc)[2][2][4][2], const Unit& u, int wr, int wc, int fr, int fq) const {
-        const int row0 = u.pm * BM + wr * 64 + fr, col0 = u.pn * BM + wc * 32 + 8 * fq;
+        const int row0 = u.pm * BM + wr * 64 + fr, col0 = u.pn * BM + wc * 32 + 4 * fq;
         if (u.nt != ntk) {
             float* pb = part + (size_t)(u.k0 >> 3) * (160 * D);
 #pragma unroll
@@ -118,42 +119,31 @@
 #pragma unroll
                         for (int bj = 0; bj < 2; ++bj)
 #pragma unroll
-                            for (int n = 0; n < 2; ++n) *(f32x4*)(xr + bj * HALF + n * 4) = acc[ai][bj][m][n]; } }
+                            for (int n = 0; n < 2; ++n) *(f32x4*)(xr + bj * HALF + n * 16) = acc[ai][bj][m][n]; } }
             return;
         }
-        f32x4 gg[2][2];
-        if (hb) {
-#pragma unroll
-            for (int bj = 0; bj < 2; ++bj)
-#pragma unroll
-                for (int n = 0; n < 2; ++n) gg[bj][n] = *(const f32x4*)(gvec + col0 + bj * HALF + n * 4); }
 #pragma unroll
         for (int ai = 0; ai < 2; ++ai)
 #pragma unroll
-            for (int m = 0; m < 4; ++m) { const int row = row0 + ai * HALF + m * 16; float* xr = X + (size_t)row * D + col0; float* orow = nullptr; const float* src = xr; float ss = 0.f;
+            for (int m = 0; m < 4; ++m) { const int row = row0 + ai * HALF + m * 16; float* xr = X + (size_t)row * D + col0; float* orow = nullptr; const float* src = xr;
                 const int b = row / LP, t = row - b * LP;
                 if (out) { if (t >= 16) orow = out + O_YP + ((size_t)(b * 4096 + t - 16)) * D + col0; }
                 if (in_prompt) src = (t < 16) ? in_meta + (size_t)t * D + col0 : in_prompt + ((size_t)(b * 4096 + t - 16)) * D + col0;
 #pragma unroll
-                for (int bj = 0; bj < 2; ++bj) { f32x4 v[2];
-#pragma unroll
-                    for (int n = 0; n < 2; ++n) { v[n] = *(const f32x4*)(src + bj * HALF + n * 4) + acc[ai][bj][m][n]; *(f32x4*)(xr + bj * HALF + n * 4) = v[n]; if (orow) *(f32x4*)(orow + bj * HALF + n * 4) = v[n]; }
-                    if (hb) { ss += ((v[0][0] * v[0][0] + v[0][1] * v[0][1]) + (v[0][2] * v[0][2] + v[0][3] * v[0][3])) + ((v[1][0] * v[1][0] + v[1][1] * v[1][1]) + (v[1][2] * v[1][2] + v[1][3] * v[1][3]));
-                        const f32x4 h0 = v[0] * gg[bj][0], h1 = v[1] * gg[bj][1]; u32x4 hw; hw.x = pk2(h0[0], h0[1]); hw.y = pk2(h0[2], h0[3]); hw.z = pk2(h1[0], h1[1]); hw.w = pk2(h1[2], h1[3]);
-                        *(u32x4*)(hb + (size_t)row * D + col0 + bj * HALF) = hw; } }
-                if (hb) { ss += __shfl_xor(ss, 16); ss += __shfl_xor(ss, 32); if (fq == 0) atomicAdd(rs + row, ss); } }
+                for (int bj = 0; bj < 2; ++bj)
+#pragma unroll
+                    for (int n = 0; n < 2; ++n) { f32x4 v = *(const f32x4*)(src + bj * HALF + n * 16) + acc[ai][bj][m][n]; *(f32x4*)(xr + bj * HALF + n * 16) = v; if (orow) *(f32x4*)(orow + bj * HALF + n * 16) = v; } }
     }
 };
 struct EpiSwiglu {
-    bf16_t* U; const float* rs;
+    bf16_t* U;
     __device__ __forceinline__ void operator()(const f32x4 (&acc)[2][2][4][2], const Unit& u, int wr, int wc, int fr, int fq) const {
         const int row0 = u.pm * BM + wr * 64 + fr, col0 = u.pn * 128 + wc * 32 + 8 * fq;
 #pragma unroll
         for (int ai = 0; ai < 2; ++ai)
 #pragma unroll
             for (int m = 0; m < 4; ++m) { bf16_t* rowp = U + (size_t)(row0 + ai * HALF + m * 16) * DFF + col0;
-                const float r = rsqrtf(rs[row0 + ai * HALF + m * 16] * (1.f / D) + EPS);
-                const f32x4 g0 = acc[ai][0][m][0] * r, u0 = acc[ai][0][m][1] * r, g1 = acc[ai][1][m][0] * r, u1 = acc[ai][1][m][1] * r; u32x4 w;
+                const f32x4 g0 = acc[ai][0][m][0], u0 = acc[ai][0][m][1], g1 = acc[ai][1][m][0], u1 = acc[ai][1][m][1]; u32x4 w;
                 w.x = pk2(siluf(g0[0]) * u0[0], siluf(g0[1]) * u0[1]); w.y = pk2(siluf(g0[2]) * u0[2], siluf(g0[3]) * u0[3]);
                 w.z = pk2(siluf(g1[0]) * u1[0], siluf(g1[1]) * u1[1]); w.w = pk2(siluf(g1[2]) * u1[2], siluf(g1[3]) * u1[3]);
                 *(u32x4*)rowp = w; }
@@ -269,7 +259,7 @@
         *(u32x4*)(WT + (size_t)orow * K + k0 + 8 * c) = o; }
     LDS_WAIT();
 }
-__device__ __forceinline__ void norm_row(const float* xrow, const float* g, bf16_t* orow, float* xcopy, int lane, const float* part, int nparts, float* rs_out = nullptr) {
+__device__ __forceinline__ void norm_row(const float* xrow, const float* g, bf16_t* orow, float* xcopy, int lane, const float* part, int nparts) {
     f32x4 v[8]; float s = 0.f;
 #pragma unroll
     for (int j = 0; j < 8; ++j) v[j] = xrow ? ((const f32x4*)xrow)[lane + 64 * j] : (f32x4){0.f, 0.f, 0.f, 0.f};
@@ -288,8 +278,7 @@
         for (int j = 0; j < 8; ++j) v[j] = v[j] + ((const f32x4*)(part + (size_t)kp * (160 * D)))[lane + 64 * j]; }
 #pragma unroll
     for (int j = 0; j < 8; ++j) s += (v[j][0] * v[j][0] + v[j][1] * v[j][1]) + (v[j][2] * v[j][2] + v[j][3] * v[j][3]);
-    const float tot = wave_sum(s); const float r = rs_out ? 1.f : rsqrtf(tot * (1.f / D) + EPS);
-    if (rs_out && lane == 0) *rs_out = tot;
+    const float r = rsqrtf(wave_sum(s) * (1.f / D) + EPS);
 #pragma unroll
     for (int j = 0; j < 8; ++j) { const f32x4 gg = ((const f32x4*)g)[lane + 64 * j]; u32x2 w; w.x = pk2(v[j][0] * r * gg[0], v[j][1] * r * gg[1]); w.y = pk2(v[j][2] * r * gg[2], v[j][3] * r * gg[3]);
         ((u32x2*)orow)[lane + 64 * j] = w; if (xcopy) ((f32x4*)xcopy)[lane + 64 * j] = v[j]; }
@@ -325,14 +314,14 @@
     LAS bf16_t* Ks = (LAS bf16_t*)(lds + 36864);
     LAS bf16_t* Vt = (LAS bf16_t*)(lds + 64512);
     LAS float* CS = (LAS float*)(lds + 92160);
-    const bf16_t* P = (const bf16_t*)(p->ws + WS_P);
-    bf16_t* MIX = (bf16_t*)(p->ws + WS_ACT);
+    const bf16_t* P = (const bf16_t*)(as_global(p->ws) + WS_P);
+    bf16_t* MIX = (bf16_t*)(as_global(p->ws) + WS_ACT);
     const bool samp = it >= 520;
     int b, hkv, q0pos, nq, rowq0;
     if (!samp) { b = it / 260; const int rem = it - b * 260; hkv = rem / 65; const int ch = rem - hkv * 65; q0pos = ch ? 16 + 64 * (ch - 1) : 0; nq = ch ? 64 : 16; rowq0 = b * LP + q0pos; }
     else { const int s = it - 520; b = s >> 2; hkv = s & 3; q0pos = PAST; nq = 4; rowq0 = NPROMPT + b * 4; }
     const int sub = tid & 15, r16 = tid >> 4;
-    const f32x4 kn = *(const f32x4*)(p->k_norm + l * 64 + sub * 4), qn = *(const f32x4*)(p->q_norm + l * 64 + sub * 4);
+    const f32x4 kn = *(const f32x4*)(as_global(p->k_norm) + l * 64 + sub * 4), qn = *(const f32x4*)(as_global(p->q_norm) + l * 64 + sub * 4);
     f32x4 kv[6], vv[6]; u32x2 qraw[8];
     if (!samp) {
 #pragma unroll
@@ -342,7 +331,7 @@
             if (pos < 0) { kv[ps] = (f32x4){0.f, 0.f, 0.f, 0.f}; vv[ps] = (f32x4){0.f, 0.f, 0.f, 0.f}; } }
     } else {
 #pragma unroll
-        for (int ps = 0; ps < 4; ++ps) { const int j = ps * 32 + r16; const size_t o = ((size_t)((l * 32 + b) * 128 + j)) * 256 + hkv * 64 + sub * 4; kv[ps] = *(const f32x4*)(p->cache_k + o); vv[ps] = *(const f32x4*)(p->cache_v + o); }
+        for (int ps = 0; ps < 4; ++ps) { const int j = ps * 32 + r16; const size_t o = ((size_t)((l * 32 + b) * 128 + j)) * 256 + hkv * 64 + sub * 4; kv[ps] = *(const f32x4*)(as_global(p->cache_k) + o); vv[ps] = *(const f32x4*)(as_global(p->cache_v) + o); }
         { kv[4] = (f32x4){0.f, 0.f, 0.f, 0.f}; vv[4] = kv[4]; kv[5] = kv[4]; vv[5] = kv[4];
           if (r16 < 4) { const bf16_t* pr = P + (size_t)(NPROMPT + b * 4 + r16) * DIN + hkv * 64 + sub * 4; const u32x2 a = *(const u32x2*)(pr + C_KA), c = *(const u32x2*)(pr + C_VA);
               kv[4] = (f32x4){bf_lo(a.x), bf_hi(a.x), bf_lo(a.y), bf_hi(a.y)}; vv[4] = (f32x4){bf_lo(c.x), bf_hi(c.x), bf_lo(c.y), bf_hi(c.y)}; } }
@@ -352,7 +341,7 @@
         if (t < nq) qraw[ps] = *(const u32x2*)(P + (size_t)(rowq0 + t) * DIN + C_QA + (hkv * 4 + g) * 64 + sub * 4); }
 #pragma unroll
     for (int r = 0; r < 3; ++r) { const int e = tid + r * 512; const int pos = q0pos - 128 + (e >> 3); float s, c; sincos_red((float)pos * INV_A[e & 7], s, c); CS[2 * e] = c; CS[2 * e + 1] = s; }
-    __syncthreads();
+    LDS_SYNC();
 #pragma unroll
     for (int ps = 0; ps < 6; ++ps) {
         const int j = ps * 32 + r16; const int pos = q0pos - 128 + j;
@@ -369,8 +358,8 @@
               for (int e = 0; e < 4; ++e) k4[e] = (sub < 2) ? (k4[e] * cc[e] - pt[e] * sn[e]) : (k4[e] * cc[e] + pt[e] * sn[e]); } }
         u32x2 kw; kw.x = pk2(k4[0], k4[1]); kw.y = pk2(k4[2], k4[3]); *(LAS u32x2*)(Ks + j * 72 + sub * 4) = kw;
         { u32x2 vw; vw.x = pk2(v4[0], v4[1]); vw.y = pk2(v4[2], v4[3]); *(LAS u32x2*)(Vt + j * 72 + sub * 4) = vw; }
-        if (!samp) { if (j >= 128 && pos >= LP - 128) { const size_t o = ((size_t)((l * 2 + b) * 128 + pos - (LP - 128))) * 256 + hkv * 64 + sub * 4; *(f32x4*)(p->out + O_CKP + o) = k4; *(f32x4*)(p->out + O_CVP + o) = v4; } }
-        else if (j >= 4 && j < 132) { const size_t o = ((size_t)((l * 32 + b) * 128 + j - 4)) * 256 + hkv * 64 + sub * 4; *(f32x4*)(p->out + O_CKS + o) = k4; *(f32x4*)(p->out + O_CVS + o) = v4; }
+        if (!samp) { if (j >= 128 && pos >= LP - 128) { const size_t o = ((size_t)((l * 2 + b) * 128 + pos - (LP - 128))) * 256 + hkv * 64 + sub * 4; *(f32x4*)(as_global(p->out) + O_CKP + o) = k4; *(f32x4*)(as_global(p->out) + O_CVP + o) = v4; } }
+        else if (j >= 4 && j < 132) { const size_t o = ((size_t)((l * 32 + b) * 128 + j - 4)) * 256 + hkv * 64 + sub * 4; *(f32x4*)(as_global(p->out) + O_CKS + o) = k4; *(f32x4*)(as_global(p->out) + O_CVS + o) = v4; }
     }
 #pragma unroll
     for (int ps = 0; ps < 8; ++ps) {
@@ -388,9 +377,9 @@
         q4 = q4 * 0.125f;
         u32x2 qw; qw.x = pk2(q4[0], q4[1]); qw.y = pk2(q4[2], q4[3]); *(LAS u32x2*)(Qs + rowl * 72 + sub * 4) = qw;
     }
-    __syncthreads();
+    LDS_SYNC();
     const int tb = (w & 1) * 32, g = w >> 1, hq = hkv * 4 + g;
-    const float sk = p->sinks[l * 16 + hq];
+    const float sk = as_global(p->sinks)[l * 16 + hq];
     const int jlo = samp ? 0 : (128 - q0pos);
 #pragma unroll 1
     for (int mt = 0; mt < 2; ++mt) {
@@ -438,10 +427,23 @@
             for (int e = 0; e < 2; ++e) { const f32x4 o0 = oacc[2 * e], o1 = oacc[2 * e + 1]; u32x4 ow; ow.x = pk2(o0[0], o0[1]); ow.y = pk2(o0[2], o0[3]); ow.z = pk2(o1[0], o1[1]); ow.w = pk2(o1[2], o1[3]);
                 *(u32x4*)(MIX + (size_t)(rowq0 + t) * D + hq * 64 + 32 * e + 8 * fq) = ow; } }
     }
-    __syncthreads();
-}
-
-__device__ __forceinline__ void chunk_item(KP p, int l, int mx, int it, LAS unsigned char* lds, int tid) {
+    LDS_SYNC();
+}
+
+struct ChunkRaw { u32x2 a[4], b[4], c[4]; };
+__device__ __forceinline__ void chunk_load(KP p, int mx, int it, int tid, ChunkRaw& r) {
+    const bf16_t* P = (const bf16_t*)(as_global(p->ws) + WS_P);
+    const bool samp = it >= 520; int h, nq, rowbase;
+    if (!samp) { const int seq = it / 65, c = it - seq * 65; const int b = seq >> 2; h = seq & 3; const int q0 = c ? 16 + 64 * (c - 1) : 0; nq = c ? 64 : 16; rowbase = b * LP + q0; }
+    else { const int s = it - 520; const int b = s >> 2; h = s & 3; nq = 4; rowbase = NPROMPT + b * 4; }
+    const int c4 = (tid & 31) * 4, tr = tid >> 5, i2 = (tid & 31) * 2;
+#pragma unroll
+    for (int ps = 0; ps < 4; ++ps) { const int t = ps * 16 + tr; r.a[ps] = (u32x2){0u, 0u}; r.b[ps] = r.a[ps]; r.c[ps] = r.a[ps];
+        if (t < nq) { const bf16_t* pr = P + (size_t)(rowbase + t) * DIN + h * 128;
+            if (mx == 0) { r.a[ps] = *(const u32x2*)(pr + c4 + C_FB); r.b[ps] = *(const u32x2*)(pr + c4 + C_QB); r.c[ps] = *(const u32x2*)(pr + c4 + C_IB); }
+            else { r.a[ps] = *(const u32x2*)(pr + C_VC + c4); r.b[ps].x = *(const unsigned*)(pr + C_QC + i2); r.b[ps].y = *(const unsigned*)(pr + C_QC + 64 + i2); r.c[ps].x = *(const unsigned*)(pr + C_KC + i2); r.c[ps].y = *(const unsigned*)(pr + C_KC + 64 + i2); } } }
+}
+__device__ __forceinline__ void chunk_item(KP p, int l, int mx, int it, int it_next, ChunkRaw& raw, LAS unsigned char* lds, int tid) {
     const int lane = tid & 63, w = tid >> 6, fr = lane & 15, fq = lane >> 4;
     LAS float* G = (LAS float*)lds;
     LAS bf16_t* Qt = (LAS bf16_t*)(lds + 32768);
@@ -450,8 +452,8 @@
     LAS bf16_t* Kst = (LAS bf16_t*)(lds + 86016);
     LAS bf16_t* As = (LAS bf16_t*)(lds + 104448);
     LAS float* TOT = (LAS float*)(lds + 113664);
-    const bf16_t* P = (const bf16_t*)(p->ws + WS_P);
-    float* INTRA = (float*)(p->ws + WS_INTRA); bf16_t* QI = (bf16_t*)(p->ws + WS_QI); float* LS = (float*)(p->ws + WS_LS); float* DEC = (float*)(p->ws + WS_DEC);
+    const bf16_t* P = (const bf16_t*)(as_global(p->ws) + WS_P);
+    float* INTRA = (float*)(as_global(p->ws) + WS_INTRA); bf16_t* QI = (bf16_t*)(as_global(p->ws) + WS_QI); float* LS = (float*)(as_global(p->ws) + WS_LS); float* DEC = (float*)(as_global(p->ws) + WS_DEC);
     const bool samp = it >= 520;
     int h, nq, rowbase, pos0;
     if (!samp) { const int seq = it / 65, c = it - seq * 65; const int b = seq >> 2; h = seq & 3; const int q0 = c ? 16 + 64 * (c - 1) : 0; nq = c ? 64 : 16; rowbase = b * LP + q0; pos0 = q0; }
@@ -461,11 +463,11 @@
     if (mx == 0) {
         u32x2 rf[4], rq[4], ri[4];
 #pragma unroll
-        for (int ps = 0; ps < 4; ++ps) { const int t = ps * 16 + tr; rf[ps] = (u32x2){0u, 0u}; rq[ps] = rf[ps]; ri[ps] = rf[ps];
-            if (t < nq) { const bf16_t* pr = P + (size_t)(rowbase + t) * DIN + h * 128 + c4; rf[ps] = *(const u32x2*)(pr + C_FB); rq[ps] = *(const u32x2*)(pr + C_QB); ri[ps] = *(const u32x2*)(pr + C_IB); } }
+        for (int ps = 0; ps < 4; ++ps) { rf[ps] = raw.a[ps]; rq[ps] = raw.b[ps]; ri[ps] = raw.c[ps]; }
+        if (it_next < NITEM) chunk_load(p, 0, it_next, tid, raw);
         float lbv[4];
 #pragma unroll
-        for (int e = 0; e < 4; ++e) { float v = 0.f; if (l == 1) { const float a0 = p->hgrn_lb[h * 128 + c4 + e], a1 = p->hgrn_lb[512 + h * 128 + c4 + e]; v = 1.f / (1.f + expf(a0 - a1)); } lbv[e] = v; }
+        for (int e = 0; e < 4; ++e) { float v = 0.f; if (l == 1) { const float a0 = as_global(p->hgrn_lb)[h * 128 + c4 + e], a1 = as_global(p->hgrn_lb)[512 + h * 128 + c4 + e]; v = 1.f / (1.f + expf(a0 - a1)); } lbv[e] = v; }
         f32x4 lf[4], kk[4];
 #pragma unroll
         for (int ps = 0; ps < 4; ++ps) { const int t = ps * 16 + tr; lf[ps] = (f32x4){0.f, 0.f, 0.f, 0.f}; kk[ps] = lf[ps];
@@ -474,18 +476,18 @@
                 for (int e = 0; e < 4; ++e) { const float ez = __expf(-fabsf(z[e])), rc = __builtin_amdgcn_rcpf(1.f + ez); const float sp = (z[e] >= 0.f) ? rc : ez * rc, sm = (z[e] >= 0.f) ? ez * rc : rc;
                     const float om = 1.f - lbv[e]; lf[ps][e] = __logf(fmaxf(lbv[e], 1e-30f) + om * sp); kk[ps][e] = om * sm; } }
             *(LAS f32x4*)(G + t * 128 + c4) = lf[ps]; }
-        __syncthreads();
+        LDS_SYNC();
         { const int seg = tid >> 7, k = tid & 127; float r[16]; float run = 0.f;
 #pragma unroll
           for (int i = 0; i < 16; ++i) { run += G[(seg * 16 + i) * 128 + k]; r[i] = run; }
           TOT[seg * 128 + k] = run;
-          __syncthreads();
+          LDS_SYNC();
           float off = 0.f;
 #pragma unroll
           for (int s2 = 0; s2 < 3; ++s2) off += (s2 < seg) ? TOT[s2 * 128 + k] : 0.f;
 #pragma unroll
           for (int i = 0; i < 16; ++i) G[(seg * 16 + i) * 128 + k] = r[i] + off; }
-        __syncthreads();
+        LDS_SYNC();
         const f32x4 gm = *(const LAS f32x4*)(G + 31 * 128 + c4), gl = *(const LAS f32x4*)(G + 63 * 128 + c4);
         const f32x4 egm = {__expf(gm[0]), __expf(gm[1]), __expf(gm[2]), __expf(gm[3])}, eglm = {__expf(gl[0] - gm[0]), __expf(gl[1] - gm[1]), __expf(gl[2] - gm[2]), __expf(gl[3] - gm[3])};
 #pragma unroll
@@ -508,9 +510,8 @@
         const int i2 = (tid & 31) * 2;
         unsigned ra[4], rb[4], rc[4], rd[4]; u32x2 ri[4];
 #pragma unroll
-        for (int ps = 0; ps < 4; ++ps) { const int t = ps * 16 + tr; ra[ps] = 0u; rb[ps] = 0u; rc[ps] = 0u; rd[ps] = 0u; ri[ps] = (u32x2){0u, 0u};
-            if (t < nq) { const bf16_t* pr = P + (size_t)(rowbase + t) * DIN + h * 128; ra[ps] = *(const unsigned*)(pr + C_QC + i2); rb[ps] = *(const unsigned*)(pr + C_QC + 64 + i2); rc[ps] = *(const unsigned*)(pr + C_KC + i2); rd[ps] = *(const unsigned*)(pr + C_KC + 64 + i2);
-                ri[ps] = *(const u32x2*)(pr + C_VC + c4); } }
+        for (int ps = 0; ps < 4; ++ps) { ri[ps] = raw.a[ps]; ra[ps] = raw.b[ps].x; rb[ps] = raw.b[ps].y; rc[ps] = raw.c[ps].x; rd[ps] = raw.c[ps].y; }
+        if (it_next < NITEM) chunk_load(p, 1, it_next, tid, raw);
 #pragma unroll
         for (int ps = 0; ps < 4; ++ps) { const int t = ps * 16 + tr; const bool valid = t < nq;
             const float q1[2] = {bf_lo(ra[ps]), bf_hi(ra[ps])}, q2[2] = {bf_lo(rb[ps]), bf_hi(rb[ps])}, k1[2] = {bf_lo(rc[ps]), bf_hi(rc[ps])}, k2[2] = {bf_lo(rd[ps]), bf_hi(rd[ps])}; const u32x2 iv = ri[ps];
@@ -527,7 +528,7 @@
             *(LAS u32x2*)(Vt + t * 136 + c4) = iv;
             if (valid) { bf16_t* qr = QI + (size_t)(rowbase + t) * 1024 + 512 + h * 128; *(unsigned*)(qr + i2) = qlo; *(unsigned*)(qr + 64 + i2) = qhi; } }
     }
-    __syncthreads();
+    LDS_SYNC();
     const int colo = mx * 512 + h * 128;
     if ((w >> 1) * 16 < nq) { const int qt = w >> 1, vh = w & 1, q = qt * 16 + fr;
       f32x4 at[4];
@@ -564,40 +565,61 @@
             acc1 = MFMA16(((bf16x8){l1[0], l1[1], l1[2], l1[3], h1[0], h1[1], h1[2], h1[3]}), kf, acc1); }
         u32x4 lw; lw.x = pk2(acc0[0], acc0[1]); lw.y = pk2(acc0[2], acc0[3]); lw.z = pk2(acc1[0], acc1[1]); lw.w = pk2(acc1[2], acc1[3]);
         *(u32x4*)(ls + (w * 16 + fr) * 128 + 32 * vp + 8 * fq) = lw; }
-    __syncthreads();
-}
-
-__device__ __forceinline__ void finish_item(KP p, int l, int mx, int it, LAS unsigned char* lds, int tid) {
+    LDS_SYNC();
+}
+
+struct FinRaw { u32x2 sw[8]; u32x4 qv[2]; u32x2 iv[4]; u32x4 g0, g1; };
+__device__ __forceinline__ FinRaw finish_load(KP p, int l, int mx, int it, int tid) { FinRaw r;
+    const int lane = tid & 63, w = tid >> 6, fr = lane & 15, fq = lane >> 4;
+    const bf16_t* P = (const bf16_t*)(as_global(p->ws) + WS_P);
+    const bf16_t* INTRA = (const bf16_t*)(as_global(p->ws) + WS_INTRA); const bf16_t* QI = (const bf16_t*)(as_global(p->ws) + WS_QI); const bf16_t* LSb = (const bf16_t*)(as_global(p->ws) + WS_LS);
+    const bool samp = it >= 520;
+    int h, nq, rowbase; const float* S = nullptr; const bf16_t* Sb = nullptr;
+    if (!samp) { const int seq = it / 65, c = it - seq * 65; const int b = seq >> 2; h = seq & 3; const int q0 = c ? 16 + 64 * (c - 1) : 0; nq = c ? 64 : 16; rowbase = b * LP + q0;
+        if (c) Sb = LSb + ((size_t)mx * NITEM + it - 1) * 16384; }
+    else { const int s = it - 520; const int b = s >> 2; h = s & 3; nq = 4; rowbase = NPROMPT + b * 4; S = (mx ? as_global(p->state_ret) : as_global(p->state_hgrn)) + ((size_t)((l * 32 + b) * 4 + h)) * 16384; }
+    const int colo = mx * 512 + h * 128;
+    const int v4 = (tid & 31) * 4, kr = tid >> 5;
+#pragma unroll
+    for (int ps = 0; ps < 8; ++ps) { r.sw[ps] = (u32x2){0u, 0u};
+        if (Sb) r.sw[ps] = *(const u32x2*)(Sb + (ps * 16 + kr) * 128 + v4);
+        else if (S) { const f32x4 f = *(const f32x4*)(S + (ps * 16 + kr) * 128 + v4); r.sw[ps].x = pk2(f[0], f[1]); r.sw[ps].y = pk2(f[2], f[3]); } }
+#pragma unroll
+    for (int q = 0; q < 2; ++q) { const int idx = tid + q * 512, t = idx >> 4, ch = idx & 15; r.qv[q] = (u32x4){0u, 0u, 0u, 0u}; if (t < nq) r.qv[q] = *(const u32x4*)(QI + (size_t)(rowbase + t) * 1024 + colo + ch * 8); }
+#pragma unroll
+    for (int tt = 0; tt < 4; ++tt) { const int t = tt * 16 + fr; r.iv[tt] = (u32x2){0u, 0u}; if (t < nq) r.iv[tt] = *(const u32x2*)(INTRA + (size_t)(rowbase + t) * 1024 + colo + w * 16 + 4 * fq); }
+    const int t8 = tid >> 3, part = tid & 7; r.g0 = (u32x4){0u, 0u, 0u, 0u}; r.g1 = r.g0;
+    if (t8 < nq) { const bf16_t* gp = P + (size_t)(rowbase + t8) * DIN + (mx ? C_GC : C_GB) + h * 128 + part * 16; r.g0 = *(const u32x4*)gp; r.g1 = *(const u32x4*)(gp + 8); }
+    return r;
+}
+__device__ __forceinline__ void finish_item(KP p, int l, int mx, int it, int it_next, int mx_next, FinRaw& raw, LAS unsigned char* lds, int tid) {
     const int lane = tid & 63, w = tid >> 6, fr = lane & 15, fq = lane >> 4;
     LAS bf16_t* St = (LAS bf16_t*)lds;
     LAS bf16_t* Qi = (LAS bf16_t*)(lds + 34816);
     LAS float* Ob = (LAS float*)(lds + 52224);
-    const bf16_t* P = (const bf16_t*)(p->ws + WS_P);
-    const float* INTRA = (const float*)(p->ws + WS_INTRA); const bf16_t* QI = (const bf16_t*)(p->ws + WS_QI); const float* LS = (const float*)(p->ws + WS_LS);
-    bf16_t* MIX = (bf16_t*)(p->ws + WS_ACT);
+    const bf16_t* P = (const bf16_t*)(as_global(p->ws) + WS_P);
+    const float* INTRA = (const float*)(as_global(p->ws) + WS_INTRA); const bf16_t* QI = (const bf16_t*)(as_global(p->ws) + WS_QI); const float* LS = (const float*)(as_global(p->ws) + WS_LS);
+    bf16_t* MIX = (bf16_t*)(as_global(p->ws) + WS_ACT);
     const bool samp = it >= 520;
     int h, nq, rowbase; const float* S = nullptr; const bf16_t* Sb = nullptr;
     if (!samp) { const int seq = it / 65, c = it - seq * 65; const int b = seq >> 2; h = seq & 3; const int q0 = c ? 16 + 64 * (c - 1) : 0; nq = c ? 64 : 16; rowbase = b * LP + q0;
         if (c) Sb = (const bf16_t*)LS + ((size_t)mx * NITEM + it - 1) * 16384; }
-    else { const int s = it - 520; const int b = s >> 2; h = s & 3; nq = 4; rowbase = NPROMPT + b * 4; S = (mx ? p->state_ret : p->state_hgrn) + ((size_t)((l * 32 + b) * 4 + h)) * 16384; }
+    else { const int s = it - 520; const int b = s >> 2; h = s & 3; nq = 4; rowbase = NPROMPT + b * 4; S = (mx ? as_global(p->state_ret) : as_global(p->state_hgrn)) + ((size_t)((l * 32 + b) * 4 + h)) * 16384; }
     const int colo = mx * 512 + h * 128;
     const int v4 = (tid & 31) * 4, kr = tid >> 5;
-    u32x2 sw[8]; u32x4 qv[2]; f32x4 iv[4]; u32x4 g0 = {0u, 0u, 0u, 0u}, g1 = {0u, 0u, 0u, 0u};
-#pragma unroll
-    for (int ps = 0; ps < 8; ++ps) { sw[ps] = (u32x2){0u, 0u};
-        if (Sb) sw[ps] = *(const u32x2*)(Sb + (ps * 16 + kr) * 128 + v4);
-        else if (S) { const f32x4 f = *(const f32x4*)(S + (ps * 16 + kr) * 128 + v4); sw[ps].x = pk2(f[0], f[1]); sw[ps].y = pk2(f[2], f[3]); } }
-#pragma unroll
-    for (int r = 0; r < 2; ++r) { const int idx = tid + r * 512, t = idx >> 4, ch = idx & 15; qv[r] = (u32x4){0u, 0u, 0u, 0u}; if (t < nq) qv[r] = *(const u32x4*)(QI + (size_t)(rowbase + t) * 1024 + colo + ch * 8); }
-#pragma unroll
-    for (int tt = 0; tt < 4; ++tt) { const int t = tt * 16 + fr; iv[tt] = (f32x4){0.f, 0.f, 0.f, 0.f}; if (t < nq) { const u32x2 u = *(const u32x2*)((const bf16_t*)INTRA + (size_t)(rowbase + t) * 1024 + colo + w * 16 + 4 * fq); iv[tt] = (f32x4){bf_lo(u.x), bf_hi(u.x), bf_lo(u.y), bf_hi(u.y)}; } }
+    u32x2 sw[8]; u32x4 qv[2]; f32x4 iv[4]; u32x4 g0, g1;
+#pragma unroll
+    for (int ps = 0; ps < 8; ++ps) sw[ps] = raw.sw[ps];
+    qv[0] = raw.qv[0]; qv[1] = raw.qv[1]; g0 = raw.g0; g1 = raw.g1;
+#pragma unroll
+    for (int tt = 0; tt < 4; ++tt) iv[tt] = (f32x4){bf_lo(raw.iv[tt].x), bf_hi(raw.iv[tt].x), bf_lo(raw.iv[tt].y), bf_hi(raw.iv[tt].y)};
+    if (it_next >= 0) { int tid2 = tid; asm volatile("" : "+v"(tid2)); raw = finish_load(p, l, mx_next, it_next, tid2); }
     const int t8 = tid >> 3, part = tid & 7;
-    if (t8 < nq) { const bf16_t* gp = P + (size_t)(rowbase + t8) * DIN + (mx ? C_GC : C_GB) + h * 128 + part * 16; g0 = *(const u32x4*)gp; g1 = *(const u32x4*)(gp + 8); }
 #pragma unroll
     for (int ps = 0; ps < 8; ++ps) { const int k = ps * 16 + kr; *(LAS u32x2*)(St + k * 136 + v4) = sw[ps]; }
 #pragma unroll
     for (int r = 0; r < 2; ++r) { const int idx = tid + r * 512, t = idx >> 4, ch = idx & 15; *(LAS u32x4*)(Qi + t * 136 + ch * 8) = qv[r]; }
-    __syncthreads();
+    LDS_SYNC();
     const float lgh = LG[h];
 #pragma unroll
     for (int tt = 0; tt < 4; ++tt) { f32x4 acc = {0.f, 0.f, 0.f, 0.f};
@@ -607,22 +629,22 @@
         if (mx == 1) acc = acc * __expf(lgh * (float)(t + 1));
         acc = acc + iv[tt];
         *(LAS f32x4*)(Ob + t * 132 + w * 16 + 4 * fq) = acc; }
-    __syncthreads();
+    LDS_SYNC();
     { const int t = t8; const LAS float* orow = Ob + t * 132 + part * 16; float o[16]; float ss = 0.f;
 #pragma unroll
       for (int j = 0; j < 4; ++j) { const f32x4 v = *(const LAS f32x4*)(orow + 4 * j); o[4 * j] = v[0]; o[4 * j + 1] = v[1]; o[4 * j + 2] = v[2]; o[4 * j + 3] = v[3]; ss += (v[0] * v[0] + v[1] * v[1]) + (v[2] * v[2] + v[3] * v[3]); }
       ss += __shfl_xor(ss, 1); ss += __shfl_xor(ss, 2); ss += __shfl_xor(ss, 4);
-      if (t < nq) { const float r = rsqrtf(ss * (1.f / 128.f) + EPS); const float* nw = (mx ? p->ret_norm : p->hgrn_norm) + l * 128 + part * 16;
+      if (t < nq) { const float r = rsqrtf(ss * (1.f / 128.f) + EPS); const float* nw = (mx ? as_global(p->ret_norm) : as_global(p->hgrn_norm)) + l * 128 + part * 16;
           const unsigned gw[8] = {g0.x, g0.y, g0.z, g0.w, g1.x, g1.y, g1.z, g1.w}; unsigned ow[8];
 #pragma unroll
           for (int j = 0; j < 8; ++j) { const float a = o[2 * j] * r * nw[2 * j] * siluf(bf_lo(gw[j])), b2 = o[2 * j + 1] * r * nw[2 * j + 1] * siluf(bf_hi(gw[j])); ow[j] = pk2(a, b2); }
           bf16_t* mp = MIX + (size_t)(rowbase + t) * D + 1024 + colo + part * 16;
           *(u32x4*)mp = (u32x4){ow[0], ow[1], ow[2], ow[3]}; *(u32x4*)(mp + 8) = (u32x4){ow[4], ow[5], ow[6], ow[7]}; } }
-    __syncthreads();
+    LDS_SYNC();
 }
 
 __device__ __forceinline__ void scan_phase(KP p, int l, int tid) {
-    bf16_t* LS = (bf16_t*)(p->ws + WS_LS); const float* DEC = (const float*)(p->ws + WS_DEC);
+    bf16_t* LS = (bf16_t*)(as_global(p->ws) + WS_LS); const float* DEC = (const float*)(as_global(p->ws) + WS_DEC);
 #define LDB4(ptr) ({ const u32x2 _u = *(const u32x2*)(ptr); (f32x4){bf_lo(_u.x), bf_hi(_u.x), bf_lo(_u.y), bf_hi(_u.y)}; })
     const int gid = blockIdx.x * 512 + tid, gsz = gridDim.x * 512;
     for (int idx = gid; idx < 131072; idx += gsz) { const int mx = idx >> 16, seq = (idx >> 13) & 7, e2 = idx & 8191, k = e2 >> 6, h = seq & 3, b = seq >> 2;
@@ -641,12 +663,12 @@
 #pragma unroll
             for (int j = 0; j < 13; ++j) { ls[j] = ln[j]; dd[j] = dn[j]; }
         }
-        float* o = p->out + (mx ? O_SRP : O_SHP) + ((size_t)((l * 2 + b) * 4 + h)) * 16384 + e2 * 2; o[0] = s0; o[1] = s1; }
+        float* o = as_global(p->out) + (mx ? O_SRP : O_SHP) + ((size_t)((l * 2 + b) * 4 + h)) * 16384 + e2 * 2; o[0] = s0; o[1] = s1; }
     for (int idx = gid; idx < 2 * 128 * 4096; idx += gsz) { const int mx = idx >> 19, s_ = (idx >> 12) & 127, e4 = idx & 4095, k = e4 >> 5, b = s_ >> 2, h = s_ & 3, it = 520 + s_;
         const size_t so = ((size_t)((l * 32 + b) * 4 + h)) * 16384 + e4 * 4;
-        const f32x4 s0 = *(const f32x4*)((mx ? p->state_ret : p->state_hgrn) + so); const f32x4 ls = LDB4(LS + ((size_t)mx * NITEM + it) * 16384 + e4 * 4);
+        const f32x4 s0 = *(const f32x4*)((mx ? as_global(p->state_ret) : as_global(p->state_hgrn)) + so); const f32x4 ls = LDB4(LS + ((size_t)mx * NITEM + it) * 16384 + e4 * 4);
         const float d = mx ? __expf(LG[h] * 4.f) : DEC[(size_t)it * 128 + k];
-        *(f32x4*)(p->out + (mx ? O_SRS : O_SHS) + so) = s0 * d + ls; }
+        *(f32x4*)(as_global(p->out) + (mx ? O_SRS : O_SHS) + so) = s0 * d + ls; }
 #undef LDB4
 }
 
@@ -720,7 +742,7 @@
     if (threadIdx.x < 2) bst[threadIdx.x] = 0u;
     const int wave_s = __builtin_amdgcn_readfirstlane(threadIdx.x >> 6);
     __syncthreads();
-    const XcdBarrier xbar = xcd_barrier_post((unsigned*)(p->ws + WS_CTL) + p->li * XCD_BAR_WORDS, bst);
+    const XcdBarrier xbar = xcd_barrier_post((unsigned*)(as_global(p->ws) + WS_CTL) + p->li * XCD_BAR_WORDS, bst);
     const int G = gridDim.x, bx = blockIdx.x;
     const int ph_lo = p->ph_lo, ph_hi = p->ph_hi;
     if (ph_lo < 0) grid.sync();
@@ -731,7 +753,7 @@
         const int l = ph / 9, kind = ph - l * 9;
         int tid = wave_s * 64 + (int)__builtin_amdgcn_mbcnt_hi(~0u, __builtin_amdgcn_mbcnt_lo(~0u, 0u)); asm volatile("" : "+v"(tid));
         const int lane = tid & 63, wave = __builtin_amdgcn_readfirstlane(tid >> 6);
-        unsigned char* wsb = p->ws; asm volatile("" : "+s"(wsb));
+        unsigned char* wsb0 = p->ws; asm volatile("" : "+s"(wsb0)); unsigned char* wsb = as_global(wsb0);
         bf16_t* WT_IN = (bf16_t*)(wsb + (l ? WS_WIN2 : WS_WIN)); bf16_t* WT_OUT = (bf16_t*)(wsb + (l ? WS_WOUT2 : WS_WOUT)); bf16_t* WT_GU = (bf16_t*)(wsb + WS_WGU); bf16_t* WT_D = (bf16_t*)(wsb + (l ? WS_WD2 : WS_WD));
         const int remG1 = (33 * 22) % G, remG3 = (33 * 44) % G;
         float* X = (float*)(wsb + WS_X); bf16_t* ACT = (bf16_t*)(wsb + WS_ACT); bf16_t* Pb = (bf16_t*)(wsb + WS_P);
@@ -743,25 +765,25 @@
                 for (int kp = 0; kp < 11; ++kp) t[kp] = *(const f32x4*)((const float*)(wsb + WS_LS) + ((size_t)kp * 160 + (row - 8192)) * D + c4);
 #pragma unroll
                 for (int kp = 0; kp < 11; ++kp) v = v + t[kp];
-                float* o = (row < NPROMPT) ? p->out + O_YP + ((size_t)(4096 + row - LP - 16)) * D + c4 : p->out + O_YS + (size_t)(row - NPROMPT) * D + c4; *(f32x4*)o = v; }
+                float* o = (row < NPROMPT) ? as_global(p->out) + O_YP + ((size_t)(4096 + row - LP - 16)) * D + c4 : as_global(p->out) + O_YS + (size_t)(row - NPROMPT) * D + c4; *(f32x4*)o = v; }
         } else if (kind == 0) {
             LAS float* scr = (LAS float*)(lds + wave * 18432);
             const int gw = bx * 8 + wave, NGW = G * 8;
             constexpr int I_IN = 32 * 88, I_OUT = 32 * 32, I_G = 32 * 88, I_D = 88 * 32, NIT = I_IN + I_OUT + 2 * I_G + I_D;
             const bool skip_i = (l == 1) && remG1 != 0, skip_od = (l == 1) && remG3 != 0, skip_g = (l == 1) && G > 88, skip_d0 = (l == 0) && G > 32;
             for (int it = gw; it < NIT; it += NGW) { int r = it;
-                if (r < I_IN) { if (!skip_i) transpose_item(p->w_in + (size_t)l * D * DIN, D, DIN, WT_IN, 3, scr, r, lane); continue; } r -= I_IN;
-                if (r < I_OUT) { if (!skip_od) transpose_item(p->w_out + (size_t)l * D * D, D, D, WT_OUT, 3, scr, r, lane); continue; } r -= I_OUT;
-                if (r < I_G) { if (!skip_g) transpose_item(p->w_gate + (size_t)l * D * DFF, D, DFF, WT_GU, 1, scr, r, lane); continue; } r -= I_G;
-                if (r < I_G) { transpose_item(p->w_up + (size_t)l * D * DFF, D, DFF, WT_GU, 2, scr, r, lane); continue; } r -= I_G;
-                if (!skip_od && !skip_d0) transpose_item(p->w_down + (size_t)l * DFF * D, DFF, D, WT_D, 3, scr, r, lane); }
-#define SRC_ROW(m) ((l == 0) ? (((m) < NPROMPT) ? ((((m) % LP) < 16) ? p->meta + (size_t)((m) % LP) * D : p->x_prompt + ((size_t)((m) / LP) * 4096 + ((m) % LP) - 16) * D) : (((m) < NTOK) ? p->x_sample + (size_t)((m) - NPROMPT) * D : (const float*)nullptr)) : (const float*)(X + (size_t)(m) * D))
+                if (r < I_IN) { if (!skip_i) transpose_item(as_global(p->w_in) + (size_t)l * D * DIN, D, DIN, WT_IN, 3, scr, r, lane); continue; } r -= I_IN;
+                if (r < I_OUT) { if (!skip_od) transpose_item(as_global(p->w_out) + (size_t)l * D * D, D, D, WT_OUT, 0, scr, r, lane); continue; } r -= I_OUT;
+                if (r < I_G) { if (!skip_g) transpose_item(as_global(p->w_gate) + (size_t)l * D * DFF, D, DFF, WT_GU, 1, scr, r, lane); continue; } r -= I_G;
+                if (r < I_G) { transpose_item(as_global(p->w_up) + (size_t)l * D * DFF, D, DFF, WT_GU, 2, scr, r, lane); continue; } r -= I_G;
+                if (!skip_od && !skip_d0) transpose_item(as_global(p->w_down) + (size_t)l * DFF * D, DFF, D, WT_D, 0, scr, r, lane); }
+#define SRC_ROW(m) ((l == 0) ? (((m) < NPROMPT) ? ((((m) % LP) < 16) ? as_global(p->meta) + (size_t)((m) % LP) * D : as_global(p->x_prompt) + ((size_t)((m) / LP) * 4096 + ((m) % LP) - 16) * D) : (((m) < NTOK) ? as_global(p->x_sample) + (size_t)((m) - NPROMPT) * D : (const float*)nullptr)) : (const float*)(X + (size_t)(m) * D))
             for (int m = gw; m + NGW < 8192 + NGW && m < 8192; m += 2 * NGW) { const int m1 = m + NGW;
-                if (m1 < 8192) norm_row2(SRC_ROW(m), SRC_ROW(m1), p->norm_mix + l * D, ACT + (size_t)m * D, ACT + (size_t)m1 * D, nullptr, nullptr, lane);
-                else norm_row(SRC_ROW(m), p->norm_mix + l * D, ACT + (size_t)m * D, nullptr, lane, nullptr, 0); }
+                if (m1 < 8192) norm_row2(SRC_ROW(m), SRC_ROW(m1), as_global(p->norm_mix) + l * D, ACT + (size_t)m * D, ACT + (size_t)m1 * D, nullptr, nullptr, lane);
+                else norm_row(SRC_ROW(m), as_global(p->norm_mix) + l * D, ACT + (size_t)m * D, nullptr, lane, nullptr, 0); }
             for (int m = 8192 + gw; m < MP; m += NGW) { const float* src = SRC_ROW(m); float* xc = (l == 0) ? X + (size_t)m * D : nullptr;
                 const bool tl = (l == 1) && m < NTOK;
-                norm_row(src, p->norm_mix + l * D, ACT + (size_t)m * D, tl ? X + (size_t)m * D : xc, lane, (const float*)(wsb + WS_LS) + (size_t)(tl ? m - 8192 : 0) * D, tl ? 11 : 0); }
+                norm_row(src, as_global(p->norm_mix) + l * D, ACT + (size_t)m * D, tl ? X + (size_t)m * D : xc, lane, (const float*)(wsb + WS_LS) + (size_t)(tl ? m - 8192 : 0) * D, tl ? 11 : 0); }
 #undef SRC_ROW
         } else if (kind == 1) {
             pg8::Gemm g{ACT, WT_IN, MP, DIN, D}; pg8::StaticOrder S; S.init(MP, DIN, D, G, bx, false); pg8::EpiBf16 E{Pb, DIN};
@@ -770,17 +792,19 @@
 #endif
             if (l == 0 && remG1 != 0 && bx >= remG1) {
                 LAS float* scr = (LAS float*)(lds + wave * 18432);
-                for (int it = (bx - remG1) * 8 + wave; it < 32 * 88; it += (G - remG1) * 8) transpose_item(p->w_in + (size_t)D * DIN, D, DIN, (bf16_t*)(wsb + WS_WIN2), 3, scr, it, lane); }
+                for (int it = (bx - remG1) * 8 + wave; it < 32 * 88; it += (G - remG1) * 8) transpose_item(as_global(p->w_in) + (size_t)D * DIN, D, DIN, (bf16_t*)(wsb + WS_WIN2), 3, scr, it, lane); }
         } else if (kind == 2) {
 #ifndef NO_ATTN
 #pragma unroll 1
             for (int it = bx; it < NITEM; it += G) attn_item(p, l, it, lds, tid);
 #endif
 #ifndef NO_CHUNK
+            { ChunkRaw raw; int it = (bx + G - (136 % G)) % G; chunk_load(p, 0, it < NITEM ? it : 0, tid, raw);
 #pragma unroll 1
-            for (int it = (bx + G - (136 % G)) % G; it < NITEM; it += G) chunk_item(p, l, 0, it, lds, tid);
+              for (; it < NITEM; it += G) chunk_item(p, l, 0, it, it + G, raw, lds, tid); }
+            { ChunkRaw raw; int it = (bx + 2 * G - (272 % G)) % G; chunk_load(p, 1, it < NITEM ? it : 0, tid, raw);
 #pragma unroll 1
-            for (int it = (bx + 2 * G - (272 % G)) % G; it < NITEM; it += G) chunk_item(p, l, 1, it, lds, tid);
+              for (; it < NITEM; it += G) chunk_item(p, l, 1, it, it + G, raw, lds, tid); }
 #endif
         } else if (kind == 3) {
 #ifndef NO_SCAN
@@ -788,38 +812,41 @@
 #endif
         } else if (kind == 4) {
 #ifndef NO_FIN
+            { FinRaw raw = finish_load(p, l, bx < NITEM ? 0 : 1, bx < NITEM ? bx : bx - NITEM, tid); int it = bx;
 #pragma unroll 1
-            for (int it = bx; it < 2 * NITEM; it += G) { if (it < NITEM) finish_item(p, l, 0, it, lds, tid); else finish_item(p, l, 1, it - NITEM, lds, tid); }
+              for (; it < 2 * NITEM; it += G) { const int nx = it + G; const bool hn = nx < 2 * NITEM; const int mxn = (nx < NITEM) ? 0 : 1, itn = hn ? (nx < NITEM ? nx : nx - NITEM) : -1;
+                  finish_item(p, l, (it < NITEM) ? 0 : 1, (it < NITEM) ? it : it - NITEM, itn, mxn, raw, lds, tid); } }
 #endif
         } else if (kind == 5 || kind == 8) {
             const int Kd = kind == 5 ? D : DFF;
             pg8::Gemm g{kind == 5 ? ACT : Pb, kind == 5 ? WT_OUT : WT_D, MP, D, Kd}; pg8::StaticOrder S; S.init(MP, D, Kd, G, bx, true);
-            pg8::EpiResid E{p->dummy ? (float*)(wsb + WS_LS) + (size_t)16 * 160 * D : X, (kind == 8 && l == 1) ? p->out : nullptr, Kd / 64, (float*)(wsb + WS_LS), p->meta, (kind == 5 && l == 0 && !p->dummy) ? p->x_prompt : nullptr,
-                               (kind == 5) ? (bf16_t*)(wsb + WS_LS + WS_HB_OFF) : nullptr, p->norm_ffn + l * D, (float*)(wsb + WS_CTL + WS_RSF_OFF) + (size_t)l * MP};
+            pg8::EpiResid E{p->dummy ? (float*)(wsb + WS_LS) + (size_t)16 * 160 * D : X, (kind == 8 && l == 1) ? as_global(p->out) : nullptr, Kd / 64, (float*)(wsb + WS_LS), as_global(p->meta), (kind == 5 && l == 0 && !p->dummy) ? as_global(p->x_prompt) : nullptr};
 #ifndef NO_G24
             pg8::gemm_phase<pg8::EpiResid>(lds, g, S, E, tid);
 #endif
             if (kind == 5 && l == 0 && G > 32 && bx >= 32) {
                 LAS float* scr = (LAS float*)(lds + wave * 18432);
-                for (int it = (bx - 32) * 8 + wave; it < 88 * 32; it += (G - 32) * 8) transpose_item(p->w_down, DFF, D, (bf16_t*)(wsb + WS_WD), 3, scr, it, lane); }
+                for (int it = (bx - 32) * 8 + wave; it < 88 * 32; it += (G - 32) * 8) transpose_item(as_global(p->w_down), DFF, D, (bf16_t*)(wsb + WS_WD), 0, scr, it, lane); }
             if (kind == 8 && l == 0 && G > 88 && bx >= 88) {
                 LAS float* scr = (LAS float*)(lds + wave * 18432);
-                for (int it = (bx - 88) * 8 + wave; it < 32 * 88; it += (G - 88) * 8) transpose_item(p->w_gate + (size_t)D * DFF, D, DFF, WT_GU, 1, scr, it, lane); }
+                for (int it = (bx - 88) * 8 + wave; it < 32 * 88; it += (G - 88) * 8) transpose_item(as_global(p->w_gate) + (size_t)D * DFF, D, DFF, WT_GU, 1, scr, it, lane); }
         } else if (kind == 6) {
             const int gw = bx * 8 + wave, NGW = G * 8;
-            bf16_t* HB = (bf16_t*)(wsb + WS_LS + WS_HB_OFF); float* RSF = (float*)(wsb + WS_CTL + WS_RSF_OFF) + (size_t)l * MP;
+            for (int m = gw; m < 8192; m += 2 * NGW) { const int m1 = m + NGW;
+                if (m1 < 8192) norm_row2(X + (size_t)m * D, X + (size_t)m1 * D, as_global(p->norm_ffn) + l * D, ACT + (size_t)m * D, ACT + (size_t)m1 * D, nullptr, nullptr, lane);
+                else norm_row(X + (size_t)m * D, as_global(p->norm_ffn) + l * D, ACT + (size_t)m * D, nullptr, lane, nullptr, 0); }
             for (int m = 8192 + gw; m < MP; m += NGW) { const bool tl = m < NTOK;
-                norm_row(tl ? X + (size_t)m * D : nullptr, p->norm_ffn + l * D, HB + (size_t)m * D, tl ? X + (size_t)m * D : nullptr, lane, (const float*)(wsb + WS_LS) + (size_t)(tl ? m - 8192 : 0) * D, tl ? 4 : 0, RSF + m); }
+                norm_row(m < NTOK ? X + (size_t)m * D : nullptr, as_global(p->norm_ffn) + l * D, ACT + (size_t)m * D, tl ? X + (size_t)m * D : nullptr, lane, (const float*)(wsb + WS_LS) + (size_t)(tl ? m - 8192 : 0) * D, tl ? 4 : 0); }
         } else {
-            pg8::Gemm g{(const bf16_t*)(wsb + WS_LS + WS_HB_OFF), WT_GU, MP, 2 * DFF, D}; pg8::StaticOrder S; S.init(MP, 2 * DFF, D, G, bx, false); pg8::EpiSwiglu E{Pb, (const float*)(wsb + WS_CTL + WS_RSF_OFF) + (size_t)l * MP};
+            pg8::Gemm g{ACT, WT_GU, MP, 2 * DFF, D}; pg8::StaticOrder S; S.init(MP, 2 * DFF, D, G, bx, false); pg8::EpiSwiglu E{Pb};
 #ifndef NO_G3
             pg8::gemm_phase<pg8::EpiSwiglu>(lds, g, S, E, tid);
 #endif
             if (l == 0 && remG3 != 0 && bx >= remG3) {
                 LAS float* scr = (LAS float*)(lds + wave * 18432);
                 for (int it = (bx - remG3) * 8 + wave; it < 32 * 32 + 88 * 32; it += (G - remG3) * 8) {
-                    if (it < 32 * 32) transpose_item(p->w_out + (size_t)D * D, D, D, (bf16_t*)(wsb + WS_WOUT2), 3, scr, it, lane);
-                    else transpose_item(p->w_down + (size_t)DFF * D, DFF, D, (bf16_t*)(wsb + WS_WD2), 3, scr, it - 32 * 32, lane); } }
+                    if (it < 32 * 32) transpose_item(as_global(p->w_out) + (size_t)D * D, D, D, (bf16_t*)(wsb + WS_WOUT2), 0, scr, it, lane);
+                    else transpose_item(as_global(p->w_down) + (size_t)DFF * D, DFF, D, (bf16_t*)(wsb + WS_WD2), 0, scr, it - 32 * 32, lane); } }
         }
         if (ph + 1 < ph_hi) xcd_barrier(xbar, tid);
     }
```
